# Kernel tuning notes

Measured on AMD Instinct MI355X. Metric: run time of the kernel, lower is better.

The kernel has to match this reference:

```python
"""Hybrid decoder trunk: 4 pre-RMSNorm residual layers followed by a final RMSNorm.

Even layers: sliding-window GQA with per-head attention sinks (mixer A) and native sparse
attention with compressed / selected / sliding branches (mixer B) run as parallel head groups
behind ONE combined input projection and ONE output projection (outputs concatenated over heads).
Odd layers: forgetting attention (FoX) over all heads.
Every layer: squared-ReLU MLP channel mixer. A and B logits carry a T5 relative-position bias
from one table shared by all layers; FoX heads use only their forget-gate decay.

Input  x: (BATCH, SEQ, D_MODEL) float32.  Output: (BATCH, SEQ, D_MODEL).
"""
import math
import jax, jax.numpy as jnp
from jax import lax
import numpy as np

D_MODEL = 2048
BATCH = 4
SEQ = 4096
DEPTH = 4

HEAD_DIM = 64
N_MIX_HEADS = D_MODEL // HEAD_DIM
A_Q_HEADS = N_MIX_HEADS // 2
A_KV_HEADS = A_Q_HEADS // 4
A_WINDOW = 128
B_Q_HEADS = N_MIX_HEADS - A_Q_HEADS
B_KV_HEADS = 2
NSA_CMP_LEN = 32
NSA_CMP_STRIDE = 16
NSA_CMP_HIDDEN = 4 * HEAD_DIM
NSA_SEL_LEN = 64
NSA_TOP_N = 16
NSA_WINDOW = 512
NSA_FORCE_SCORE = 1.0e4
C_HEADS = N_MIX_HEADS
D_FF = 4 * D_MODEL
REL_BUCKETS = 32
REL_MAX_DIST = 1024
REL_HEADS = A_Q_HEADS + B_Q_HEADS
Q_BLOCK = 128
RMS_EPS = 1e-6
ATTN_SCALE = HEAD_DIM ** -0.5
EVEN_SIZES = (A_Q_HEADS * HEAD_DIM, A_KV_HEADS * HEAD_DIM, A_KV_HEADS * HEAD_DIM, B_Q_HEADS * HEAD_DIM) + (B_KV_HEADS * HEAD_DIM,) * 6 + (3 * B_Q_HEADS,)
EVEN_IN = sum(EVEN_SIZES)
EVEN_MIX = (A_Q_HEADS + B_Q_HEADS) * HEAD_DIM
C_MIX = C_HEADS * HEAD_DIM
ODD_IN = 3 * C_MIX + C_HEADS


def rms_norm(x, g):
    xf = x.astype(jnp.float32)
    y = xf * lax.rsqrt(jnp.mean(xf * xf, axis=-1, keepdims=True) + RMS_EPS)
    return (y * g.astype(jnp.float32)).astype(x.dtype)


def rel_bucket(dist):
    n = jnp.maximum(dist, 0)
    max_exact = REL_BUCKETS // 2
    nf = jnp.maximum(n, 1).astype(jnp.float32)
    large = max_exact + (jnp.log(nf / max_exact) / math.log(REL_MAX_DIST / max_exact) * (REL_BUCKETS - max_exact)).astype(jnp.int32)
    return jnp.where(n < max_exact, n, jnp.minimum(large, REL_BUCKETS - 1))


def head_bias(tab, dist, g, r):
    b = tab[rel_bucket(dist)]
    return jnp.moveaxis(b, -1, 0).reshape(g, r, *dist.shape)


def masked_softmax(s, mask):
    s = jnp.where(mask, s.astype(jnp.float32), -jnp.inf)
    m = jnp.max(s, axis=-1, keepdims=True)
    m = jnp.where(jnp.isfinite(m), m, 0.0)
    e = jnp.exp(s - m)
    return e / jnp.maximum(jnp.sum(e, axis=-1, keepdims=True), 1e-30)


def sink_softmax(s, mask, sink):
    s = jnp.where(mask, s.astype(jnp.float32), -jnp.inf)
    m = jnp.maximum(jnp.max(s, axis=-1, keepdims=True), sink)
    e = jnp.exp(s - m)
    return e / (jnp.sum(e, axis=-1, keepdims=True) + jnp.exp(sink - m))


def swa_sink_attention(q, k, v, sinks, tab):
    B, T = q.shape[0], q.shape[1]
    G, R = A_KV_HEADS, A_Q_HEADS // A_KV_HEADS
    nb = T // Q_BLOCK
    n_prev = -(-A_WINDOW // Q_BLOCK)
    n_keys = (n_prev + 1) * Q_BLOCK

    def band(t):
        tp = jnp.pad(t, ((0, 0), (n_prev * Q_BLOCK, 0), (0, 0), (0, 0)))
        parts = [tp[:, j * Q_BLOCK:j * Q_BLOCK + T].reshape(B, nb, Q_BLOCK, G, HEAD_DIM) for j in range(n_prev + 1)]
        return jnp.concatenate(parts, axis=2)

    kb, vb = band(k), band(v)
    qb = q.reshape(B, nb, Q_BLOCK, G, R, HEAD_DIM)
    kk = jnp.arange(n_keys)
    dist = jnp.arange(Q_BLOCK)[:, None] + n_prev * Q_BLOCK - kk[None, :]
    kpos = jnp.arange(nb)[:, None] * Q_BLOCK - n_prev * Q_BLOCK + kk[None, :]
    mask = ((dist >= 0) & (dist < A_WINDOW))[None] & (kpos >= 0)[:, None, :]
    s = jnp.einsum('bnqgrd,bnkgd->bgrnqk', qb, kb) * ATTN_SCALE
    s = s.astype(jnp.float32) + head_bias(tab, dist, G, R)[:, :, None]
    p = sink_softmax(s, mask, sinks.astype(jnp.float32).reshape(G, R, 1, 1, 1))
    o = jnp.einsum('bgrnqk,bnkgd->bnqgrd', p.astype(v.dtype), vb)
    return o.reshape(B, T, A_Q_HEADS * HEAD_DIM)


def nsa_compress(kv, pe, w1, w2):
    T = kv.shape[1]
    n_cmp = (T - NSA_CMP_LEN) // NSA_CMP_STRIDE + 1
    idx = (jnp.arange(n_cmp) * NSA_CMP_STRIDE)[:, None] + jnp.arange(NSA_CMP_LEN)[None, :]
    blocks = kv[:, idx] + pe[None, None, :, None, :]
    hid = jax.nn.gelu(jnp.einsum('bnlgd,ldf->bngf', blocks, w1.reshape(NSA_CMP_LEN, HEAD_DIM, NSA_CMP_HIDDEN)))
    return jnp.einsum('bngf,fd->bngd', hid, w2)


def nsa_attention(q, k_c, v_c, k_s, v_s, k_w, v_w, gates, tab):
    B, T = q.shape[0], q.shape[1]
    G, R = B_KV_HEADS, B_Q_HEADS // B_KV_HEADS
    nb = T // Q_BLOCK
    NC = k_c.shape[1]
    NS = T // NSA_SEL_LEN
    top_n = min(NSA_TOP_N, NS)
    cstart = jnp.arange(NC) * NSA_CMP_STRIDE
    cend = cstart + NSA_CMP_LEN - 1
    sstart = jnp.arange(NS) * NSA_SEL_LEN
    overlap = ((cstart[:, None] < sstart[None, :] + NSA_SEL_LEN) & (cstart[:, None] + NSA_CMP_LEN > sstart[None, :])).astype(jnp.float32)
    tab_g = jnp.transpose(tab.reshape(REL_BUCKETS, G, R), (1, 0, 2))
    g_ids = jnp.arange(G)[None, :, None, None]
    ks_blk = jnp.transpose(k_s.reshape(B, NS, NSA_SEL_LEN, G, HEAD_DIM), (0, 3, 1, 2, 4))
    vs_blk = jnp.transpose(v_s.reshape(B, NS, NSA_SEL_LEN, G, HEAD_DIM), (0, 3, 1, 2, 4))
    kw_pad = jnp.pad(k_w, ((0, 0), (NSA_WINDOW, 0), (0, 0), (0, 0)))
    vw_pad = jnp.pad(v_w, ((0, 0), (NSA_WINDOW, 0), (0, 0), (0, 0)))
    take_blocks = jax.vmap(jax.vmap(lambda blk, ix: blk[ix]))
    q_blocks = jnp.transpose(q.reshape(B, nb, Q_BLOCK, G, R, HEAD_DIM), (1, 0, 2, 3, 4, 5))
    g_blocks = jnp.transpose(gates.reshape(B, nb, Q_BLOCK, G, R, 3), (1, 0, 2, 3, 4, 5))
    blk_ids = jnp.arange(NS)

    def one_block(args):
        i, qb, gb = args
        qpos = i * Q_BLOCK + jnp.arange(Q_BLOCK)
        dc = qpos[:, None] - cend[None, :]
        s_c = jnp.einsum('bqgrd,bcgd->bgrqc', qb, k_c) * ATTN_SCALE
        p_c = masked_softmax(s_c.astype(jnp.float32) + head_bias(tab, dc, G, R), dc >= 0)
        o_c = jnp.einsum('bgrqc,bcgd->bqgrd', p_c.astype(v_c.dtype), v_c)
        imp = jnp.einsum('bgrqc,cs->bgqs', p_c, overlap)
        cur = qpos // NSA_SEL_LEN
        forced = (blk_ids[None, :] == 0) | (blk_ids[None, :] == cur[:, None]) | (blk_ids[None, :] == cur[:, None] - 1)
        future = sstart[None, :] > qpos[:, None]
        imp = jnp.where(future, -jnp.inf, jnp.where(forced, NSA_FORCE_SCORE, imp))
        top_val, top_idx = lax.top_k(imp, top_n)
        n_sel = top_n * NSA_SEL_LEN
        ks = take_blocks(ks_blk, top_idx).reshape(B, G, Q_BLOCK, n_sel, HEAD_DIM)
        vs = take_blocks(vs_blk, top_idx).reshape(B, G, Q_BLOCK, n_sel, HEAD_DIM)
        kpos_s = (top_idx[..., None] * NSA_SEL_LEN + jnp.arange(NSA_SEL_LEN)).reshape(B, G, Q_BLOCK, n_sel)
        ds = qpos[None, None, :, None] - kpos_s
        mask_s = jnp.repeat(jnp.isfinite(top_val), NSA_SEL_LEN, axis=-1) & (ds >= 0)
        bias_s = jnp.moveaxis(tab_g[g_ids, rel_bucket(ds)], -1, 2)
        s_s = jnp.einsum('bqgrd,bgqkd->bgrqk', qb, ks) * ATTN_SCALE
        p_s = masked_softmax(s_s.astype(jnp.float32) + bias_s, mask_s[:, :, None])
        o_s = jnp.einsum('bgrqk,bgqkd->bqgrd', p_s.astype(vs.dtype), vs)
        kw = lax.dynamic_slice_in_dim(kw_pad, i * Q_BLOCK, Q_BLOCK + NSA_WINDOW, axis=1)
        vw = lax.dynamic_slice_in_dim(vw_pad, i * Q_BLOCK, Q_BLOCK + NSA_WINDOW, axis=1)
        kpos_w = i * Q_BLOCK - NSA_WINDOW + jnp.arange(Q_BLOCK + NSA_WINDOW)
        dw = qpos[:, None] - kpos_w[None, :]
        mask_w = (dw >= 0) & (dw < NSA_WINDOW) & (kpos_w >= 0)[None, :]
        s_w = jnp.einsum('bqgrd,bkgd->bgrqk', qb, kw) * ATTN_SCALE
        p_w = masked_softmax(s_w.astype(jnp.float32) + head_bias(tab, dw, G, R), mask_w)
        o_w = jnp.einsum('bgrqk,bkgd->bqgrd', p_w.astype(vw.dtype), vw)
        g = jax.nn.sigmoid(gb.astype(jnp.float32)).astype(qb.dtype)
        o = g[..., 0:1] * o_c + g[..., 1:2] * o_s + g[..., 2:3] * o_w
        return o.reshape(B, Q_BLOCK, B_Q_HEADS * HEAD_DIM)

    out = lax.map(one_block, (jnp.arange(nb), q_blocks, g_blocks))
    return jnp.transpose(out, (1, 0, 2, 3)).reshape(B, T, B_Q_HEADS * HEAD_DIM)


def forgetting_attention(q, k, v, f_logit):
    B, T, H = q.shape[0], q.shape[1], q.shape[2]
    nb = T // Q_BLOCK
    c = jnp.moveaxis(jnp.cumsum(jax.nn.log_sigmoid(f_logit.astype(jnp.float32)), axis=1), 1, 2)
    q_blocks = jnp.transpose(q.reshape(B, nb, Q_BLOCK, H, HEAD_DIM), (1, 0, 2, 3, 4))
    c_blocks = jnp.transpose(c.reshape(B, H, nb, Q_BLOCK), (2, 0, 1, 3))
    kpos = jnp.arange(T)

    def one_block(args):
        i, qb, cq = args
        qpos = i * Q_BLOCK + jnp.arange(Q_BLOCK)
        s = jnp.einsum('bqhd,bkhd->bhqk', qb, k).astype(jnp.float32) * ATTN_SCALE
        s = s + cq[..., None] - c[:, :, None, :]
        p = masked_softmax(s, kpos[None, :] <= qpos[:, None])
        return jnp.einsum('bhqk,bkhd->bqhd', p.astype(v.dtype), v)

    out = lax.map(one_block, (jnp.arange(nb), q_blocks, c_blocks))
    return jnp.transpose(out, (1, 0, 2, 3, 4)).reshape(B, T, H * HEAD_DIM)


def even_mixer(h, w_in, w_out, sinks, pe_k, pe_v, ck_w1, ck_w2, cv_w1, cv_w2, rel_bias):
    B, T = h.shape[0], h.shape[1]
    splits = [int(s) for s in np.cumsum(EVEN_SIZES)[:-1]]
    qa, ka, va, qb, kc, vc, ksl, vsl, kwn, vwn, gt = jnp.split(h @ w_in, splits, axis=-1)
    heads = lambda t, n: t.reshape(B, T, n, HEAD_DIM)
    a_out = swa_sink_attention(heads(qa, A_Q_HEADS), heads(ka, A_KV_HEADS), heads(va, A_KV_HEADS), sinks, rel_bias[:, :A_Q_HEADS])
    k_cmp = nsa_compress(heads(kc, B_KV_HEADS), pe_k, ck_w1, ck_w2)
    v_cmp = nsa_compress(heads(vc, B_KV_HEADS), pe_v, cv_w1, cv_w2)
    b_out = nsa_attention(heads(qb, B_Q_HEADS), k_cmp, v_cmp, heads(ksl, B_KV_HEADS), heads(vsl, B_KV_HEADS), heads(kwn, B_KV_HEADS), heads(vwn, B_KV_HEADS), gt, rel_bias[:, A_Q_HEADS:])
    return jnp.concatenate([a_out, b_out], axis=-1) @ w_out


def odd_mixer(h, w_in, w_out, f_bias):
    B, T = h.shape[0], h.shape[1]
    q, k, v, f = jnp.split(h @ w_in, [C_MIX, 2 * C_MIX, 3 * C_MIX], axis=-1)
    heads = lambda t: t.reshape(B, T, C_HEADS, HEAD_DIM)
    return forgetting_attention(heads(q), heads(k), heads(v), f + f_bias) @ w_out


def setup_inputs(seed: int = 0) -> dict:
    key = jax.random.key(seed)
    ks = jax.random.split(key, 20)
    ne = (DEPTH + 1) // 2
    no = DEPTH // 2
    nrm = lambda k, shape, scale: jax.random.normal(k, shape, jnp.float32) * scale
    flat_cmp = NSA_CMP_LEN * HEAD_DIM
    return {
        'x': nrm(ks[0], (BATCH, SEQ, D_MODEL), 1.0),
        'rel_bias': nrm(ks[1], (REL_BUCKETS, REL_HEADS), 0.3),
        'norm_mix': 1.0 + nrm(ks[2], (DEPTH, D_MODEL), 0.05),
        'norm_ffn': 1.0 + nrm(ks[3], (DEPTH, D_MODEL), 0.05),
        'norm_final': 1.0 + nrm(ks[4], (D_MODEL,), 0.05),
        'w_in_even': nrm(ks[5], (ne, D_MODEL, EVEN_IN), D_MODEL ** -0.5),
        'w_out_even': nrm(ks[6], (ne, EVEN_MIX, D_MODEL), EVEN_MIX ** -0.5),
        'a_sinks': nrm(ks[7], (ne, A_Q_HEADS), 0.5),
        'nsa_pe_k': nrm(ks[8], (ne, NSA_CMP_LEN, HEAD_DIM), 0.1),
        'nsa_pe_v': nrm(ks[9], (ne, NSA_CMP_LEN, HEAD_DIM), 0.1),
        'nsa_cmp_k_w1': nrm(ks[10], (ne, flat_cmp, NSA_CMP_HIDDEN), flat_cmp ** -0.5),
        'nsa_cmp_k_w2': nrm(ks[11], (ne, NSA_CMP_HIDDEN, HEAD_DIM), NSA_CMP_HIDDEN ** -0.5),
        'nsa_cmp_v_w1': nrm(ks[12], (ne, flat_cmp, NSA_CMP_HIDDEN), flat_cmp ** -0.5),
        'nsa_cmp_v_w2': nrm(ks[13], (ne, NSA_CMP_HIDDEN, HEAD_DIM), NSA_CMP_HIDDEN ** -0.5),
        'w_in_odd': nrm(ks[14], (no, D_MODEL, ODD_IN), D_MODEL ** -0.5),
        'w_out_odd': nrm(ks[15], (no, C_MIX, D_MODEL), C_MIX ** -0.5),
        'fox_fgate_b': 3.0 + nrm(ks[16], (no, C_HEADS), 0.5),
        'w_ffn_up': nrm(ks[17], (DEPTH, D_MODEL, D_FF), D_MODEL ** -0.5),
        'w_ffn_down': nrm(ks[18], (DEPTH, D_FF, D_MODEL), D_FF ** -0.5),
    }


def reference(x, rel_bias, norm_mix, norm_ffn, norm_final, w_in_even, w_out_even, a_sinks, nsa_pe_k, nsa_pe_v, nsa_cmp_k_w1, nsa_cmp_k_w2, nsa_cmp_v_w1, nsa_cmp_v_w2, w_in_odd, w_out_odd, fox_fgate_b, w_ffn_up, w_ffn_down):
    for layer in range(DEPTH):
        h = rms_norm(x, norm_mix[layer])
        if layer % 2 == 0:
            e = layer // 2
            x = x + even_mixer(h, w_in_even[e], w_out_even[e], a_sinks[e], nsa_pe_k[e], nsa_pe_v[e], nsa_cmp_k_w1[e], nsa_cmp_k_w2[e], nsa_cmp_v_w1[e], nsa_cmp_v_w2[e], rel_bias)
        else:
            o = layer // 2
            x = x + odd_mixer(h, w_in_odd[o], w_out_odd[o], fox_fgate_b[o])
        h = rms_norm(x, norm_ffn[layer])
        u = jax.nn.relu(h @ w_ffn_up[layer])
        x = x + (u * u) @ w_ffn_down[layer]
    return rms_norm(x, norm_final)
```

## Files before the change

### kernel.hip

```cpp
#include <hip/hip_runtime.h>
#include <hip/hip_cooperative_groups.h>
#include <cstdio>
#include <cstdint>
#include <cmath>
namespace cg = cooperative_groups;
__device__ __forceinline__ int mk_ltid() { int t = threadIdx.x; asm volatile("" : "+v"(t)); return t; }
__device__ __forceinline__ int mk_bid() { int t = blockIdx.x; asm volatile("" : "+s"(t)); return t; }
__device__ __forceinline__ int mk_grid() { int t = gridDim.x; asm volatile("" : "+s"(t)); return t; }
namespace pg8 {
#define PG8_LAS __attribute__((address_space(3)))
typedef unsigned short bf16_t;
typedef short bf16x8 __attribute__((ext_vector_type(8)));
typedef float f32x4 __attribute__((ext_vector_type(4)));
typedef unsigned u32x4 __attribute__((ext_vector_type(4)));
constexpr int BM = 256, BK = 64, HALF = 128, HTB = HALF * BK * 2  , STAGE_BYTES = 8 * HTB, NXCD = 8, WGM = 8;

__host__ __device__ __forceinline__ int lds_byte(int r, int c) { const int st = (r >> 4) * 2 + (c >> 5), rr = r & 15, cc = c & 31, ob = rr * 64 + cc * 2; return st * 1024 + (ob ^ (((ob >> 9) & 1) << 5)); }
__host__ __device__ __forceinline__ void stage_rc(int b, int& R, int& C) { const int st = b / 1024, sb = b % 1024, swz = sb ^ (((sb >> 9) & 1) << 5); R = (st >> 1) * 16 + swz / 64; C = (st & 1) * 32 + (swz % 64) / 2; }
__host__ __device__ __forceinline__ int perm32(int rho) { const int n = rho >> 4, i = rho & 15; return 8 * (i >> 2) + 4 * n + (i & 3); }

struct Unit { int pm, pn; };
struct Gemm { const bf16_t* A; const bf16_t* Bt; int M, N, K; };

struct StaticOrder {
    int nM, nN, nwg, G, c;
    __host__ __device__ void init(int M, int N, int G_, int c_) { nM = M / BM; nN = N / BM; nwg = nM * nN; G = G_; c = c_; }
    __host__ __device__ bool next(int i, Unit& u) const {
        const long L = (long)i * G + c; if (L >= nwg) return false;
        int wgid = (int)L; { const int q = nwg / NXCD, r = nwg % NXCD, xcd = wgid % NXCD, off = wgid / NXCD; wgid = (xcd < r ? xcd * (q + 1) : r * (q + 1) + (xcd - r) * q) + off; }
        const int nig = WGM * nN, gid = wgid / nig, fm = gid * WGM, gsz = (nM - fm) < WGM ? (nM - fm) : WGM;
        u.pm = fm + ((wgid % nig) % gsz); u.pn = (wgid % nig) / gsz; return true;
    }
    __device__ __forceinline__ void a_ready(const Unit&) const {}
    __device__ __forceinline__ void done(const Unit&) const {}
};

__device__ __forceinline__ unsigned cvt_pk_bf16(float lo, float hi) { unsigned r; asm volatile("v_cvt_pk_bf16_f32 %0, %1, %2" : "=v"(r) : "v"(lo), "v"(hi)); return r; }
typedef float f32x2 __attribute__((ext_vector_type(2)));
template <int ACT  > struct EpiBf16 {
    static constexpr bool PERM = true, AFTER_DRAIN = false;
    bf16_t* O; int ldc;
    __device__ __forceinline__ void operator()(const f32x4 (&acc)[2][2][4][2], const Unit& u, int wr, int wc, int fr, int fq) const {
        const int row0 = u.pm * BM + wr * 64 + fr; const int col0 = u.pn * BM + wc * 32 + 8 * fq;
#pragma unroll
        for (int ai = 0; ai < 2; ++ai)
#pragma unroll
            for (int m = 0; m < 4; ++m) { bf16_t* rowp = O + (size_t)(row0 + ai * HALF + m * 16) * ldc + col0;
#pragma unroll
                for (int bj = 0; bj < 2; ++bj) { f32x4 v0 = acc[ai][bj][m][0], v1 = acc[ai][bj][m][1];
                    if (ACT == 2) {
#pragma unroll
                        for (int e = 0; e < 4; ++e) { float a = v0[e] > 0.f ? v0[e] : 0.f; v0[e] = a * a; float b = v1[e] > 0.f ? v1[e] : 0.f; v1[e] = b * b; } }
                    u32x4 w; w.x = cvt_pk_bf16(v0[0], v0[1]); w.y = cvt_pk_bf16(v0[2], v0[3]); w.z = cvt_pk_bf16(v1[0], v1[1]); w.w = cvt_pk_bf16(v1[2], v1[3]);
                    *(u32x4*)(rowp + bj * HALF) = w; } }
    }
};
struct EpiRes {
    static constexpr bool PERM = false, AFTER_DRAIN = false;
    const float* base; float* out; int ldc;
    __device__ __forceinline__ void operator()(const f32x4 (&acc)[2][2][4][2], const Unit& u, int wr, int wc, int fr, int fq) const {
        const int row0 = u.pm * BM + wr * 64 + fr; const int col0 = u.pn * BM + wc * 32 + 4 * fq;
#pragma unroll
        for (int ai = 0; ai < 2; ++ai)
#pragma unroll
            for (int m = 0; m < 4; ++m) { const size_t off = (size_t)(row0 + ai * HALF + m * 16) * ldc + col0;
#pragma unroll
                for (int bj = 0; bj < 2; ++bj)
#pragma unroll
                    for (int n = 0; n < 2; ++n) { const f32x4 b = *(const f32x4*)(base + off + bj * HALF + n * 16); *(f32x4*)(out + off + bj * HALF + n * 16) = b + acc[ai][bj][m][n]; } }
    }
};
template <class Epi, class Sched, bool ALIGN_EPI = false, bool SP2 = false>
__device__ __forceinline__ void gemm_phase(PG8_LAS unsigned char* lds, const Gemm g, const Sched& S, const Epi& E) {
    const int tid = mk_ltid(), wid = __builtin_amdgcn_readfirstlane(tid >> 6), lane = tid & 63, wr = wid >> 2, wc = wid & 3, fr = lane & 15, fq = lane >> 4;
    const int K = g.K, nt = K / BK;
    unsigned voffA[2], voffB[2];
#pragma unroll
    for (int i = 0; i < 2; ++i) { int R, C; stage_rc(tid * 16 + i * 8192, R, C); const int Rb = Epi::PERM ? ((R & ~31) + perm32(R & 31)) : R;
        voffA[i] = (unsigned)(R * K + C) * 2u; voffB[i] = (unsigned)(Rb * K + C) * 2u; }
    const size_t kstep = (size_t)(BK * 2);
    const size_t hstep = (size_t)HALF * K * 2;
    const size_t tstep = 2 * hstep;
    const unsigned ldsw = (unsigned)wid * 1024u;
    const int aoff = lds_byte(wr * 64 + fr, fq * 8), boff = lds_byte(wc * 32 + fr, fq * 8);
#define PG8_SA(b, h) (((b) * 2 + (h)) * HTB)
#define PG8_SB(b, h) ((4 + (b) * 2 + (h)) * HTB)
#define PG8_STAGE(bufoff, gbase, voff) do { _Pragma("unroll") for (int _i = 0; _i < 2; ++_i) \
        __builtin_amdgcn_global_load_lds((const unsigned*)((const char*)(gbase) + (voff)[_i]), (PG8_LAS unsigned*)(lds + (bufoff) + ldsw + _i * 8192), 16, 0, 0); } while (0)
#define PG8_LDA(dst, b, h) do { _Pragma("unroll") for (int m = 0; m < 4; ++m) _Pragma("unroll") for (int k = 0; k < 2; ++k) dst[m][k] = *(const PG8_LAS bf16x8*)(lds + PG8_SA(b, h) + aoff + m * 2048 + k * 1024); } while (0)
#define PG8_LDB(dst, b, h) do { _Pragma("unroll") for (int n = 0; n < 2; ++n) _Pragma("unroll") for (int k = 0; k < 2; ++k) dst[n][k] = *(const PG8_LAS bf16x8*)(lds + PG8_SB(b, h) + boff + n * 2048 + k * 1024); } while (0)
#define PG8_MMA(ai, bj, At, Bt) do { __builtin_amdgcn_s_setprio(1); _Pragma("unroll") for (int m = 0; m < 4; ++m) _Pragma("unroll") for (int n = 0; n < 2; ++n) _Pragma("unroll") for (int k = 0; k < 2; ++k) \
        acc[ai][bj][m][n] = __builtin_amdgcn_mfma_f32_16x16x32_bf16(Bt[n][k], At[m][k], acc[ai][bj][m][n], 0, 0, 0); __builtin_amdgcn_s_setprio(0); } while (0)
#define PG8_WAIT_V(n) asm volatile("s_waitcnt vmcnt(" #n ")" ::: "memory")
#define PG8_WAIT_L(n) asm volatile("s_waitcnt lgkmcnt(" #n ")" ::: "memory")
#define PG8_BAR __builtin_amdgcn_s_barrier()
#define PG8_SCHED __builtin_amdgcn_sched_barrier(0)
    Unit cur, nxt; int ui = 0;
    if (!S.next(0, cur)) return;
    f32x4 acc[2][2][4][2];
#pragma unroll
    for (int a = 0; a < 2; ++a)
#pragma unroll
        for (int b = 0; b < 2; ++b)
#pragma unroll
            for (int m = 0; m < 4; ++m)
#pragma unroll
                for (int n = 0; n < 2; ++n) acc[a][b][m][n] = (f32x4){0.f, 0.f, 0.f, 0.f};
    bf16x8 At[4][2], B0[2][2], B1[2][2];
    const char* cA = (const char*)g.A + (size_t)cur.pm * tstep; const char* cB = (const char*)g.Bt + (size_t)cur.pn * tstep;
    S.a_ready(cur);
    if constexpr (SP2) {
        PG8_STAGE(PG8_SB(0, 0), cB, voffB); PG8_STAGE(PG8_SB(0, 1), cB + hstep, voffB); PG8_STAGE(PG8_SA(0, 0), cA, voffA); PG8_STAGE(PG8_SA(0, 1), cA + hstep, voffA);
        if (wr == 1) PG8_BAR;
        PG8_WAIT_V(2); PG8_BAR;
        PG8_STAGE(PG8_SB(1, 0), cB + kstep, voffB); PG8_STAGE(PG8_SA(1, 0), cA + kstep, voffA); PG8_STAGE(PG8_SB(1, 1), cB + hstep + kstep, voffB);
        PG8_WAIT_V(6); PG8_BAR;
    } else {
        PG8_STAGE(PG8_SB(0, 0), cB, voffB); PG8_STAGE(PG8_SA(0, 0), cA, voffA); PG8_STAGE(PG8_SB(0, 1), cB + hstep, voffB); PG8_STAGE(PG8_SA(0, 1), cA + hstep, voffA);
        if (wr == 1) PG8_BAR;
        PG8_WAIT_V(4); PG8_BAR;
        PG8_STAGE(PG8_SB(1, 0), cB + kstep, voffB); PG8_STAGE(PG8_SA(1, 0), cA + kstep, voffA); PG8_STAGE(PG8_SB(1, 1), cB + hstep + kstep, voffB);
        PG8_WAIT_V(6); PG8_BAR;
    }
    for (;;) {
        const bool has_next = S.next(ui + 1, nxt);
        const char* nA = has_next ? (const char*)g.A + (size_t)nxt.pm * tstep : cA; const char* nB = has_next ? (const char*)g.Bt + (size_t)nxt.pn * tstep : cB;
        for (int t = 0; t < nt; t += 2) {
            const bool last = (t == nt - 2);
            const char* a1 = cA + (size_t)(t + 1) * kstep;
            const char* a2 = last ? nA : cA + (size_t)(t + 2) * kstep; const char* b2 = last ? nB : cB + (size_t)(t + 2) * kstep;
            const char* a3 = a2 + kstep; const char* b3 = b2 + kstep;
            if (last && has_next) S.a_ready(nxt);
            if constexpr (SP2) {
            PG8_LDB(B0, 0, 0); PG8_LDB(B1, 0, 1); PG8_SCHED; PG8_LDA(At, 0, 0); PG8_STAGE(PG8_SA(1, 1), a1 + hstep, voffA);
            PG8_WAIT_V(8); PG8_WAIT_L(0); PG8_BAR; PG8_MMA(0, 0, At, B0); PG8_MMA(0, 1, At, B1); PG8_BAR; PG8_SCHED;
            PG8_LDA(At, 0, 1); PG8_STAGE(PG8_SB(0, 0), b2, voffB); PG8_STAGE(PG8_SB(0, 1), b2 + hstep, voffB); PG8_STAGE(PG8_SA(0, 0), a2, voffA);
            PG8_WAIT_V(8); PG8_WAIT_L(0); PG8_BAR; PG8_MMA(1, 0, At, B0); PG8_MMA(1, 1, At, B1); PG8_BAR; PG8_SCHED;
            PG8_LDB(B0, 1, 0); PG8_LDB(B1, 1, 1); PG8_SCHED; PG8_LDA(At, 1, 0); PG8_STAGE(PG8_SA(0, 1), a2 + hstep, voffA);
            PG8_WAIT_V(8); PG8_WAIT_L(0); PG8_BAR; PG8_MMA(0, 0, At, B0); PG8_MMA(0, 1, At, B1); PG8_BAR; PG8_SCHED;
            PG8_LDA(At, 1, 1); PG8_STAGE(PG8_SB(1, 0), b3, voffB); PG8_STAGE(PG8_SB(1, 1), b3 + hstep, voffB); PG8_STAGE(PG8_SA(1, 0), a3, voffA);
            PG8_WAIT_V(8); PG8_WAIT_L(0); PG8_BAR; PG8_MMA(1, 0, At, B0); PG8_MMA(1, 1, At, B1); PG8_BAR; PG8_SCHED;
            } else {
            PG8_LDB(B0, 0, 0); PG8_SCHED; PG8_LDA(At, 0, 0); PG8_STAGE(PG8_SA(1, 1), a1 + hstep, voffA);
            PG8_WAIT_L(8); PG8_BAR; PG8_WAIT_L(0); PG8_MMA(0, 0, At, B0); PG8_BAR; PG8_SCHED;
            PG8_LDB(B1, 0, 1); PG8_STAGE(PG8_SB(0, 0), b2, voffB);
            PG8_BAR; PG8_WAIT_L(0); PG8_MMA(0, 1, At, B1); PG8_BAR;
            PG8_LDA(At, 0, 1); PG8_STAGE(PG8_SA(0, 0), a2, voffA);
            PG8_BAR; PG8_WAIT_L(0); PG8_MMA(1, 0, At, B0); PG8_BAR; PG8_SCHED;
            PG8_STAGE(PG8_SB(0, 1), b2 + hstep, voffB);
            PG8_WAIT_V(6); PG8_BAR; PG8_MMA(1, 1, At, B1); PG8_BAR;
            PG8_LDB(B0, 1, 0); PG8_SCHED; PG8_LDA(At, 1, 0); PG8_STAGE(PG8_SA(0, 1), a2 + hstep, voffA);
            PG8_WAIT_L(8); PG8_BAR; PG8_WAIT_L(0); PG8_MMA(0, 0, At, B0); PG8_BAR; PG8_SCHED;
            PG8_LDB(B1, 1, 1); PG8_STAGE(PG8_SB(1, 0), b3, voffB);
            PG8_BAR; PG8_WAIT_L(0); PG8_MMA(0, 1, At, B1); PG8_BAR;
            PG8_LDA(At, 1, 1); PG8_STAGE(PG8_SA(1, 0), a3, voffA);
            PG8_BAR; PG8_WAIT_L(0); PG8_MMA(1, 0, At, B0); PG8_BAR; PG8_SCHED;
            PG8_STAGE(PG8_SB(1, 1), b3 + hstep, voffB);
            PG8_WAIT_V(6); PG8_BAR; PG8_MMA(1, 1, At, B1); PG8_BAR;
            }
        }
        if constexpr (ALIGN_EPI) { if (wr == 0) PG8_BAR; }
        if constexpr (!Epi::AFTER_DRAIN) { E(acc, cur, wr, wc, fr, fq); S.done(cur); }
        if (!has_next) break;
#pragma unroll
        for (int a = 0; a < 2; ++a)
#pragma unroll
            for (int b = 0; b < 2; ++b)
#pragma unroll
                for (int m = 0; m < 4; ++m)
#pragma unroll
                    for (int n = 0; n < 2; ++n) acc[a][b][m][n] = (f32x4){0.f, 0.f, 0.f, 0.f};
        cur = nxt; cA = nA; cB = nB; ++ui;
        if constexpr (ALIGN_EPI) { if (wr == 1) PG8_BAR; }
    }
    PG8_WAIT_V(0);
    if constexpr (!ALIGN_EPI) { if (wr == 0) PG8_BAR; }
    PG8_BAR;
    if constexpr (Epi::AFTER_DRAIN) { E.fused(acc, cur, wr, wc, fr, fq, lds, wid, lane); S.done(cur); }
#undef PG8_SA
#undef PG8_SB
#undef PG8_STAGE
#undef PG8_LDA
#undef PG8_LDB
#undef PG8_MMA
#undef PG8_WAIT_V
#undef PG8_WAIT_L
#undef PG8_BAR
#undef PG8_SCHED
}
}

#define LAS __attribute__((address_space(3)))
typedef unsigned short bf16_t;
typedef short v8s __attribute__((ext_vector_type(8)));
typedef short v4s __attribute__((ext_vector_type(4)));
typedef float v4f __attribute__((ext_vector_type(4)));
typedef float v16f __attribute__((ext_vector_type(16)));
typedef unsigned v4u __attribute__((ext_vector_type(4)));
typedef unsigned v2u __attribute__((ext_vector_type(2)));

constexpr int DM = 2048, NB = 4, SEQ = 4096, MTOK = NB * SEQ, DFF = 8192;
constexpr int EVEN_IN = 3376, EVEN_PAD = 3584, ODD_IN = 6176, ODD_PAD = 6400;
constexpr int E_QA = 0, E_KA = 1024, E_VA = 1280, E_QB = 1536, E_KC = 2560, E_VC = 2688, E_KS = 2816, E_VS = 2944, E_KW = 3072, E_VW = 3200, E_GT = 3328;
constexpr int O_Q = 0, O_K = 2048, O_V = 4096, O_F = 6144;
constexpr float LOG2E = 1.4426950408889634f;
constexpr float C1 = 0.125f * LOG2E;
constexpr float RMS_EPS = 1e-6f;

constexpr size_t MiB = 1u << 20;
constexpr size_t WS_WUP = 16 * MiB, WS_WDN = 144 * MiB, WS_WIE = 272 * MiB, WS_WIO = 300 * MiB, WS_WOE = 350 * MiB, WS_WOO = 366 * MiB;
constexpr size_t WS_CW1 = 382 * MiB, WS_CW2 = 386 * MiB, WS_KCMP = 387 * MiB, WS_VCMP = 387 * MiB + 512 * 1024, WS_C = 388 * MiB;
constexpr size_t WS_XN = 392 * MiB, WS_QKV = 456 * MiB, WS_AO = 656 * MiB, WS_H = 456 * MiB, WS_END = 720 * MiB;

constexpr int KP = 144, VP = 144, TILEB = 64 * 144;
constexpr int LDS_BYTES = 160 * 1024;

struct Args { const float* in[19]; float* out; unsigned char* ws; };
__device__ __forceinline__ const unsigned char __attribute__((address_space(4)))* karg_base() {
    const unsigned char __attribute__((address_space(4)))* kp = (const unsigned char __attribute__((address_space(4)))*)__builtin_amdgcn_kernarg_segment_ptr();
    asm volatile("" : "+s"(kp)); return kp; }
__device__ __forceinline__ const float* arg_in(int i) { return *(const float* const __attribute__((address_space(4)))*)(karg_base() + 8 * i); }
__device__ __forceinline__ float* arg_out() { return *(float* const __attribute__((address_space(4)))*)(karg_base() + 8 * 19); }
__device__ __forceinline__ unsigned char* arg_ws() { return *(unsigned char* const __attribute__((address_space(4)))*)(karg_base() + 8 * 20); }

__device__ __forceinline__ unsigned pkbf(float lo, float hi) {
    typedef float f2 __attribute__((ext_vector_type(2))); typedef __bf16 b2 __attribute__((ext_vector_type(2)));
    f2 v = {lo, hi}; b2 b = __builtin_convertvector(v, b2); return __builtin_bit_cast(unsigned, b);
}
__device__ __forceinline__ float bf2f(unsigned short u) { return __uint_as_float(((unsigned)u) << 16); }
__device__ __forceinline__ float ex2(float x) { return __builtin_amdgcn_exp2f(x); }
__device__ __forceinline__ void lds_add(LAS unsigned* p, unsigned v) { (void)__hip_atomic_fetch_add(p, v, __ATOMIC_RELAXED, __HIP_MEMORY_SCOPE_WORKGROUP); }
__device__ __forceinline__ void lds_or(LAS unsigned* p, unsigned v) { (void)__hip_atomic_fetch_or(p, v, __ATOMIC_RELAXED, __HIP_MEMORY_SCOPE_WORKGROUP); }
__device__ __forceinline__ int crow(int r, int hi) { return (r & 3) + 8 * (r >> 2) + 4 * hi; }
__device__ __forceinline__ v16f mfma32(v8s a, v8s b, v16f c) { return __builtin_amdgcn_mfma_f32_32x32x16_bf16(a, b, c, 0, 0, 0); }
__device__ __forceinline__ float wave_sum(float v) {
#pragma unroll
    for (int o = 1; o < 64; o <<= 1) v += __shfl_xor(v, o);
    return v;
}

__device__ __forceinline__ void tr_load(float (&v)[32], const float* W, int K, int N, int item, int lane) {
    const int nblk = (N + 31) / 32, kb = item / nblk, nb = item - kb * nblk, k0 = 64 * kb, n0 = 32 * nb;
    const int nn = n0 + (lane & 31); const bool ok = nn < N;
    const float* p = W + (size_t)(k0 + (lane >> 5)) * N + (ok ? nn : 0);
#pragma unroll
    for (int i = 0; i < 32; ++i) { const float x = p[(size_t)(2 * i) * N]; v[i] = ok ? x : 0.f; }
}
__device__ __forceinline__ void tr_put(const float (&v)[32], LAS float* scr, int lane) {
#pragma unroll
    for (int i = 0; i < 32; ++i) scr[(2 * i + (lane >> 5)) * 33 + (lane & 31)] = v[i];
}
__device__ __forceinline__ void tr_store(bf16_t* WT, int K, int N, LAS float* scr, int item, int lane) {
    const int nblk = (N + 31) / 32, kb = item / nblk, nb = item - kb * nblk, k0 = 64 * kb, n0 = 32 * nb;
    const int c = lane & 7;
#pragma unroll
    for (int j = 0; j < 4; ++j) { const int n = (lane >> 3) + 8 * j; const LAS float* s = scr + (8 * c) * 33 + n;
        v4u o; o.x = pkbf(s[0 * 33], s[1 * 33]); o.y = pkbf(s[2 * 33], s[3 * 33]); o.z = pkbf(s[4 * 33], s[5 * 33]); o.w = pkbf(s[6 * 33], s[7 * 33]);
        *(v4u*)(WT + (size_t)(n0 + n) * K + k0 + 8 * c) = o; }
}

__device__ __forceinline__ void prologue_phase(LAS unsigned char* lds) {
    const int tid = mk_ltid(), lane = tid & 63, wave = __builtin_amdgcn_readfirstlane(tid >> 6);
    LAS float* scr = (LAS float*)(lds + wave * 16384);
    const int gw = mk_bid() * 8 + wave, NGW = mk_grid() * 8;
    for (int mi = 0; mi < 24; ++mi) {
        unsigned char* ws = arg_ws();
        const float* W; int K, N; bf16_t* WT;
        if (mi < 4) { W = arg_in(17) + (size_t)mi * DM * DFF; K = DM; N = DFF; WT = (bf16_t*)(ws + WS_WUP) + (size_t)mi * DFF * DM; }
        else if (mi < 8) { const int L = mi - 4; W = arg_in(18) + (size_t)L * DFF * DM; K = DFF; N = DM; WT = (bf16_t*)(ws + WS_WDN) + (size_t)L * DM * DFF; }
        else if (mi < 10) { const int e = mi - 8; W = arg_in(5) + (size_t)e * DM * EVEN_IN; K = DM; N = EVEN_IN; WT = (bf16_t*)(ws + WS_WIE) + (size_t)e * EVEN_PAD * DM; }
        else if (mi < 12) { const int e = mi - 10; W = arg_in(14) + (size_t)e * DM * ODD_IN; K = DM; N = ODD_IN; WT = (bf16_t*)(ws + WS_WIO) + (size_t)e * ODD_PAD * DM; }
        else if (mi < 14) { const int e = mi - 12; W = arg_in(6) + (size_t)e * DM * DM; K = DM; N = DM; WT = (bf16_t*)(ws + WS_WOE) + (size_t)e * DM * DM; }
        else if (mi < 16) { const int e = mi - 14; W = arg_in(15) + (size_t)e * DM * DM; K = DM; N = DM; WT = (bf16_t*)(ws + WS_WOO) + (size_t)e * DM * DM; }
        else if (mi < 20) { const int e = (mi - 16) & 1, kv = (mi - 16) >> 1; W = arg_in(kv ? 12 : 10) + (size_t)e * 2048 * 256; K = 2048; N = 256; WT = (bf16_t*)(ws + WS_CW1) + (size_t)(e * 2 + kv) * 256 * 2048; }
        else { const int e = (mi - 20) & 1, kv = (mi - 20) >> 1; W = arg_in(kv ? 13 : 11) + (size_t)e * 256 * 64; K = 256; N = 64; WT = (bf16_t*)(ws + WS_CW2) + (size_t)(e * 2 + kv) * 64 * 256; }
        const int nitems = (K / 64) * ((N + 31) / 32);
        float v[32];
        int it = gw;
        if (it < nitems) tr_load(v, W, K, N, it, lane);
        while (it < nitems) {
            tr_put(v, scr, lane);
            const int nx = it + NGW;
            if (nx < nitems) tr_load(v, W, K, N, nx, lane);
            asm volatile("s_waitcnt lgkmcnt(0)" ::: "memory");
            tr_store(WT, K, N, scr, it, lane);
            asm volatile("s_waitcnt lgkmcnt(0)" ::: "memory");
            it = nx;
        }
    }
}

__device__ __forceinline__ void norm_phase(const float* X, const float* g, bf16_t* XN, float* OUTF) {
    const int tid = mk_ltid(), lane = tid & 63, wave = tid >> 6;
    const int gw = mk_bid() * 8 + wave, NGW = mk_grid() * 8;
    v4f gv[8];
#pragma unroll
    for (int j = 0; j < 8; ++j) gv[j] = *((const v4f*)g + lane + 64 * j);
    for (int m = gw; m < MTOK; m += NGW) {
        const v4f* xr = (const v4f*)(X + (size_t)m * DM) + lane;
        v4f v[8]; float s = 0.f;
#pragma unroll
        for (int j = 0; j < 8; ++j) { v[j] = xr[64 * j]; s += (v[j].x * v[j].x + v[j].y * v[j].y) + (v[j].z * v[j].z + v[j].w * v[j].w); }
        const float r = 1.0f / sqrtf(wave_sum(s) * (1.f / DM) + RMS_EPS);
        if (OUTF) {
            v4f* o = (v4f*)(OUTF + (size_t)m * DM) + lane;
#pragma unroll
            for (int j = 0; j < 8; ++j) o[64 * j] = v[j] * r * gv[j];
        } else {
            v2u* o = (v2u*)(XN + (size_t)m * DM) + lane;
#pragma unroll
            for (int j = 0; j < 8; ++j) { const v4f y = v[j] * r * gv[j]; v2u w; w.x = pkbf(y.x, y.y); w.y = pkbf(y.z, y.w); o[64 * j] = w; }
        }
    }
}

__device__ __forceinline__ void qk_tile(const LAS unsigned char* Kt, const v8s (&qf)[4], v16f& p0, v16f& p1, int r32, int hi) {
    const LAS unsigned char* kb = Kt + r32 * KP + hi * 16;
    v16f z;
#pragma unroll
    for (int r = 0; r < 16; ++r) z[r] = 0.f;
    p0 = z; p1 = z;
#pragma unroll
    for (int s = 0; s < 4; ++s) {
        const v8s a0 = *(const LAS v8s*)(kb + s * 32);
        const v8s a1 = *(const LAS v8s*)(kb + 32 * KP + s * 32);
        p0 = mfma32(a0, qf[s], p0); p1 = mfma32(a1, qf[s], p1);
    }
}
__device__ __forceinline__ v4s trrd(const LAS unsigned char* p) { return __builtin_bit_cast(v4s, __builtin_amdgcn_ds_read_tr16_b64_v4i16((LAS v4s*)p)); }
__device__ __forceinline__ void pv_tile(const LAS unsigned char* Vt, const v16f& p0, const v16f& p1, v16f (&oT)[2], int lane) {
    const int hi = lane >> 5;
    v4u w[4];
    w[0] = (v4u){pkbf(p0[0], p0[1]), pkbf(p0[2], p0[3]), pkbf(p0[4], p0[5]), pkbf(p0[6], p0[7])};
    w[1] = (v4u){pkbf(p0[8], p0[9]), pkbf(p0[10], p0[11]), pkbf(p0[12], p0[13]), pkbf(p0[14], p0[15])};
    w[2] = (v4u){pkbf(p1[0], p1[1]), pkbf(p1[2], p1[3]), pkbf(p1[4], p1[5]), pkbf(p1[6], p1[7])};
    w[3] = (v4u){pkbf(p1[8], p1[9]), pkbf(p1[10], p1[11]), pkbf(p1[12], p1[13]), pkbf(p1[14], p1[15])};
    const LAS unsigned char* vb = Vt + (4 * hi + ((lane & 15) >> 2)) * VP + (16 * ((lane >> 4) & 1) + 4 * (lane & 3)) * 2;
#pragma unroll
    for (int dt = 0; dt < 2; ++dt)
#pragma unroll
        for (int ks = 0; ks < 4; ++ks) {
            const int kvb = 16 * (ks & 1) + 32 * (ks >> 1);
            const v4s lo = trrd(vb + kvb * VP + dt * 64), h4 = trrd(vb + (kvb + 8) * VP + dt * 64);
            const v8s af = (v8s){lo[0], lo[1], lo[2], lo[3], h4[0], h4[1], h4[2], h4[3]};
            oT[dt] = mfma32(af, __builtin_bit_cast(v8s, w[ks]), oT[dt]);
        }
}
__device__ __forceinline__ void softmax_step(v16f& p0, v16f& p1, v16f (&oT)[2], float& m, float& l) {
    float mx = fmaxf(p0[0], p1[0]);
#pragma unroll
    for (int r = 1; r < 16; ++r) mx = fmaxf(mx, fmaxf(p0[r], p1[r]));
    mx = fmaxf(mx, __shfl_xor(mx, 32));
    const float mn = fmaxf(m, mx);
    const float mu = (mn == -INFINITY) ? 0.f : mn;
    const float alpha = ex2(m - mu);
    float rs = 0.f;
#pragma unroll
    for (int r = 0; r < 16; ++r) { p0[r] = ex2(p0[r] - mu); p1[r] = ex2(p1[r] - mu); rs += p0[r] + p1[r]; }
    l = l * alpha + rs; m = mn;
#pragma unroll
    for (int r = 0; r < 16; ++r) { oT[0][r] *= alpha; oT[1][r] *= alpha; }
}
__device__ __forceinline__ v4u ld_tile(const bf16_t* base, int row0, int pitch, int tid) { return *(const v4u*)(base + (size_t)(row0 + (tid >> 3)) * pitch + (tid & 7) * 8); }
__device__ __forceinline__ void st_tile(LAS unsigned char* T, v4u v, int tid) { *(LAS v4u*)(T + (tid >> 3) * KP + (tid & 7) * 16) = v; }
__device__ __forceinline__ void store_o(bf16_t* Orow, const v16f (&o)[2], int hi) {
#pragma unroll
    for (int dt = 0; dt < 2; ++dt)
#pragma unroll
        for (int g = 0; g < 4; ++g) { v2u w; w.x = pkbf(o[dt][4 * g], o[dt][4 * g + 1]); w.y = pkbf(o[dt][4 * g + 2], o[dt][4 * g + 3]);
            *(v2u*)(Orow + dt * 32 + 8 * g + 4 * hi) = w; }
}
__device__ __forceinline__ int rel_bucket(int n) {
    if (n < 16) return n;
    const float v = __log2f((float)n * (1.f / 16.f)) * (16.f / 6.f) + 1e-5f;
    const int b = 16 + (int)v; return b < 31 ? b : 31;
}

__device__ __forceinline__ void cumsum_phase(LAS unsigned char* lds, const bf16_t* QKV, const float* fb, float* CL2) {
    const int tid = mk_ltid(), lane = tid & 63, wave = tid >> 6;
    LAS float* wtot = (LAS float*)lds;
    for (int u = mk_bid(); u < NB * 32; u += mk_grid()) {
        const int b = u >> 5, h = u & 31; const float bias = fb[h];
        float v[8]; float run = 0.f;
#pragma unroll
        for (int i = 0; i < 8; ++i) { const int t = tid * 8 + i; const float x = bf2f(QKV[(size_t)(b * SEQ + t) * ODD_PAD + O_F + h]) + bias;
            const float ls = fminf(x, 0.f) - log1pf(expf(-fabsf(x))); run += ls; v[i] = run; }
        float inc = run;
#pragma unroll
        for (int o = 1; o < 64; o <<= 1) { const float t = __shfl_up(inc, o); if (lane >= o) inc += t; }
        __syncthreads();
        if (lane == 63) wtot[wave] = inc;
        __syncthreads();
        float off = inc - run;
        for (int w2 = 0; w2 < wave; ++w2) off += wtot[w2];
        float* o = CL2 + (size_t)u * SEQ + tid * 8;
#pragma unroll
        for (int i = 0; i < 8; ++i) o[i] = (v[i] + off) * LOG2E;
    }
}

__device__ __forceinline__ void fox_phase(LAS unsigned char* lds, const bf16_t* QKV, const float* CL2, bf16_t* AO) {
    const int tid = mk_ltid(), lane = tid & 63, w = __builtin_amdgcn_readfirstlane(tid >> 6), r32 = lane & 31, hi = lane >> 5;
    LAS unsigned char* KT = lds; LAS unsigned char* VT = lds + 2 * TILEB; LAS float* KB = (LAS float*)(lds + 4 * TILEB);
    for (int j = mk_bid(); j < NB * 32 * 16; j += mk_grid()) {
        const int rr = j >> 7, bh = j & 127, i2 = rr >> 1; int sel = rr & 1; if (i2 & 1) sel ^= 1;
        const int qb = 15 - (2 * i2 + sel), b = bh >> 5, h = bh & 31;
        const int q0 = qb * 256, qw0 = q0 + 32 * w, qpos = qw0 + r32;
        const bf16_t* Qg = QKV + (size_t)(b * SEQ + qpos) * ODD_PAD + O_Q + h * 64 + hi * 8;
        v8s qf[4];
#pragma unroll
        for (int s = 0; s < 4; ++s) qf[s] = *(const v8s*)(Qg + s * 16);
        const bf16_t* Kg = QKV + (size_t)(b * SEQ) * ODD_PAD + O_K + h * 64;
        const bf16_t* Vg = QKV + (size_t)(b * SEQ) * ODD_PAD + O_V + h * 64;
        const float* cl = CL2 + (size_t)(b * 32 + h) * SEQ;
        const int nt = (q0 + 256) / 64;
        v16f oT[2];
#pragma unroll
        for (int r = 0; r < 16; ++r) { oT[0][r] = 0.f; oT[1][r] = 0.f; }
        float m = -INFINITY, l = 0.f;
        __syncthreads();
        v4u kr = ld_tile(Kg, 0, ODD_PAD, tid), vr = ld_tile(Vg, 0, ODD_PAD, tid); float cr = (tid < 64) ? cl[tid] : 0.f;
        for (int t = 0; t < nt; ++t) {
            const int buf = t & 1;
            st_tile(KT + buf * TILEB, kr, tid); st_tile(VT + buf * TILEB, vr, tid); if (tid < 64) KB[buf * 64 + tid] = cr;
            __syncthreads();
            if (t + 1 < nt) { kr = ld_tile(Kg, 64 * (t + 1), ODD_PAD, tid); vr = ld_tile(Vg, 64 * (t + 1), ODD_PAD, tid); if (tid < 64) cr = cl[64 * (t + 1) + tid]; }
            if (64 * t <= qw0 + 31) {
                v16f p0, p1;
                qk_tile(KT + buf * TILEB, qf, p0, p1, r32, hi);
                const bool diag = (64 * t + 63 > qw0);
                const LAS float* kbp = KB + buf * 64 + 4 * hi;
#pragma unroll
                for (int g = 0; g < 4; ++g) {
                    const v4f b0 = *(const LAS v4f*)(kbp + 8 * g), b1 = *(const LAS v4f*)(kbp + 32 + 8 * g);
#pragma unroll
                    for (int e = 0; e < 4; ++e) { const int r = 4 * g + e; const int kv = 64 * t + 8 * g + 4 * hi + e;
                        float s0 = p0[r] * C1 - b0[e], s1 = p1[r] * C1 - b1[e];
                        if (diag) { if (kv > qpos) s0 = -INFINITY; if (kv + 32 > qpos) s1 = -INFINITY; }
                        p0[r] = s0; p1[r] = s1; }
                }
                softmax_step(p0, p1, oT, m, l);
                pv_tile(VT + buf * TILEB, p0, p1, oT, lane);
            }
        }
        l += __shfl_xor(l, 32);
        const float inv = 1.f / l;
#pragma unroll
        for (int r = 0; r < 16; ++r) { oT[0][r] *= inv; oT[1][r] *= inv; }
        store_o(AO + (size_t)(b * SEQ + qpos) * DM + h * 64, oT, hi);
    }
}

__device__ __forceinline__ float gelu_tanh(float x) {
    const float u = 0.7978845608028654f * (x + 0.044715f * x * x * x);
    const float t = 1.f - 2.f / (1.f + __expf(2.f * u));
    return 0.5f * x * (1.f + t);
}
__device__ __forceinline__ void compress_unit(LAS unsigned char* lds, int u, const bf16_t* QKV, const float* pe_k, const float* pe_v,
                                              const bf16_t* CW1  , const bf16_t* CW2  , bf16_t* KCMP, bf16_t* VCMP) {
    const int tid = mk_ltid(), lane = tid & 63, w = __builtin_amdgcn_readfirstlane(tid >> 6), r32 = lane & 31, hi = lane >> 5;
    const int kv = u >> 6, b = (u >> 4) & 3, g = (u >> 3) & 1, ch = u & 7;
    const float* pe = kv ? pe_v : pe_k;
    const bf16_t* W1 = CW1 + (size_t)kv * 256 * 2048; const bf16_t* W2 = CW2 + (size_t)kv * 64 * 256;
    bf16_t* OUT = (kv ? VCMP : KCMP) + (size_t)((b * 2 + g) * 256 + ch * 32) * 64;
    const int n = ch * 32 + r32;
    const bf16_t* Ag = QKV + (size_t)(b * SEQ + 16 * n) * EVEN_PAD + (kv ? E_VC : E_KC) + g * 64 + hi * 8;
    const bf16_t* Bg = W1 + (size_t)(32 * w + r32) * 2048 + hi * 8;
    LAS bf16_t* HID = (LAS bf16_t*)lds;
    LAS float* PE = (LAS float*)(lds + 20480);
    v16f acc;
#pragma unroll
    for (int r = 0; r < 16; ++r) acc[r] = 0.f;
    __syncthreads();
    *(LAS v4f*)(PE + tid * 4) = *(const v4f*)(pe + tid * 4);
    __syncthreads();
#pragma unroll 8
    for (int st = 0; st < 128; ++st) {
        const int li = st >> 2, d0 = (st & 3) * 16;
        const v4u ar = *(const v4u*)(Ag + (size_t)li * EVEN_PAD + d0);
        const v4f pa = *(const LAS v4f*)(PE + li * 64 + d0 + hi * 8), pb = *(const LAS v4f*)(PE + li * 64 + d0 + hi * 8 + 4);
        const v8s bfr = *(const v8s*)(Bg + st * 16);
        v4u aw;
        aw.x = pkbf(__uint_as_float(ar.x << 16) + pa.x, __uint_as_float(ar.x & 0xffff0000u) + pa.y);
        aw.y = pkbf(__uint_as_float(ar.y << 16) + pa.z, __uint_as_float(ar.y & 0xffff0000u) + pa.w);
        aw.z = pkbf(__uint_as_float(ar.z << 16) + pb.x, __uint_as_float(ar.z & 0xffff0000u) + pb.y);
        aw.w = pkbf(__uint_as_float(ar.w << 16) + pb.z, __uint_as_float(ar.w & 0xffff0000u) + pb.w);
        acc = mfma32(__builtin_bit_cast(v8s, aw), bfr, acc);
    }
#pragma unroll
    for (int r = 0; r < 16; ++r) HID[crow(r, hi) * 264 + 32 * w + r32] = (bf16_t)(pkbf(gelu_tanh(acc[r]), 0.f) & 0xffffu);
    __syncthreads();
    if (w < 2) {
        v16f o;
#pragma unroll
        for (int r = 0; r < 16; ++r) o[r] = 0.f;
        const bf16_t* B2 = W2 + (size_t)(32 * w + r32) * 256 + hi * 8;
#pragma unroll
        for (int st = 0; st < 16; ++st) {
            const v8s af = *(const LAS v8s*)(HID + r32 * 264 + st * 16 + hi * 8);
            const v8s bfr = *(const v8s*)(B2 + st * 16);
            o = mfma32(af, bfr, o);
        }
#pragma unroll
        for (int r = 0; r < 16; ++r) { const int nl = crow(r, hi); const bool valid = (ch * 32 + nl) < 255;
            OUT[(size_t)nl * 64 + 32 * w + r32] = valid ? (bf16_t)(pkbf(o[r], 0.f) & 0xffffu) : (bf16_t)0; }
    }
}

__device__ __forceinline__ void swa_unit(LAS unsigned char* lds, int u, const bf16_t* QKV, const float* relb, const float* sinks, bf16_t* AO) {
    const int tid = mk_ltid(), lane = tid & 63, w = __builtin_amdgcn_readfirstlane(tid >> 6), r32 = lane & 31, hi = lane >> 5;
    LAS unsigned char* KT = lds; LAS unsigned char* VT = lds + 2 * TILEB; LAS float* TB = (LAS float*)(lds + 4 * TILEB);
    const int qblk = u >> 4, b = (u >> 2) & 3, g = u & 3;
    const int hq = 4 * g + (w >> 1), q0 = 64 * qblk, qw0 = q0 + 32 * (w & 1), qpos = qw0 + r32;
    __syncthreads();
    { const int hh = tid >> 7, d = tid & 127; TB[tid] = relb[rel_bucket(d) * 32 + 4 * g + hh] * LOG2E; }
    const bf16_t* Qg = QKV + (size_t)(b * SEQ + qpos) * EVEN_PAD + E_QA + hq * 64 + hi * 8;
    v8s qf[4];
#pragma unroll
    for (int s = 0; s < 4; ++s) qf[s] = *(const v8s*)(Qg + s * 16);
    const bf16_t* Kg = QKV + (size_t)(b * SEQ) * EVEN_PAD + E_KA + g * 64;
    const bf16_t* Vg = QKV + (size_t)(b * SEQ) * EVEN_PAD + E_VA + g * 64;
    const int t1 = qblk, t0 = (qblk >= 2) ? qblk - 2 : 0;
    v16f oT[2];
#pragma unroll
    for (int r = 0; r < 16; ++r) { oT[0][r] = 0.f; oT[1][r] = 0.f; }
    float m = -INFINITY, l = 0.f;
    const LAS float* tb = TB + (w >> 1) * 128;
    v4u kr = ld_tile(Kg, 64 * t0, EVEN_PAD, tid), vr = ld_tile(Vg, 64 * t0, EVEN_PAD, tid);
    for (int t = t0; t <= t1; ++t) {
        const int buf = t & 1;
        st_tile(KT + buf * TILEB, kr, tid); st_tile(VT + buf * TILEB, vr, tid);
        __syncthreads();
        if (t + 1 <= t1) { kr = ld_tile(Kg, 64 * (t + 1), EVEN_PAD, tid); vr = ld_tile(Vg, 64 * (t + 1), EVEN_PAD, tid); }
        if (64 * t + 63 >= qw0 - 127 && 64 * t <= qw0 + 31) {
            v16f p0, p1;
            qk_tile(KT + buf * TILEB, qf, p0, p1, r32, hi);
#pragma unroll
            for (int r = 0; r < 16; ++r) {
                const int d0 = qpos - (64 * t + crow(r, hi)), d1 = d0 - 32;
                const float s0 = p0[r] * C1 + tb[d0 & 127], s1 = p1[r] * C1 + tb[d1 & 127];
                p0[r] = (d0 >= 0 && d0 < 128) ? s0 : -INFINITY; p1[r] = (d1 >= 0 && d1 < 128) ? s1 : -INFINITY;
            }
            softmax_step(p0, p1, oT, m, l);
            pv_tile(VT + buf * TILEB, p0, p1, oT, lane);
        }
    }
    l += __shfl_xor(l, 32);
    const float sk = sinks[hq] * LOG2E;
    const float mf = fmaxf(m, sk);
    const float a = ex2(m - mf);
    const float inv = a / (l * a + ex2(sk - mf));
#pragma unroll
    for (int r = 0; r < 16; ++r) { oT[0][r] *= inv; oT[1][r] *= inv; }
    store_o(AO + (size_t)(b * SEQ + qpos) * DM + hq * 64, oT, hi);
}

__device__ __forceinline__ void evenA_phase(LAS unsigned char* lds, const bf16_t* QKV, const float* relb, const float* sinks, const float* pe_k, const float* pe_v,
                                            const bf16_t* CW1, const bf16_t* CW2, bf16_t* KCMP, bf16_t* VCMP, bf16_t* AO) {
    for (int u = mk_bid(); u < 128 + 1024; u += mk_grid()) {
        if (u < 128) compress_unit(lds, u, QKV, pe_k, pe_v, CW1, CW2, KCMP, VCMP);
        else swa_unit(lds, u - 128, QKV, relb, sinks, AO);
    }
}

constexpr int NSA_TBS = 1028;
constexpr int NSA_OFF_TB = 4 * TILEB, NSA_OFF_IMP = NSA_OFF_TB + 8 * NSA_TBS * 4, NSA_OFF_SEL = NSA_OFF_IMP + 32 * 64 * 4, NSA_OFF_UNI = NSA_OFF_SEL + 32 * 8;

__device__ __forceinline__ void nsa_phase(LAS unsigned char* lds, const bf16_t* QKV, const float* relb, const bf16_t* KCMP, const bf16_t* VCMP, bf16_t* AO) {
    const int tid = mk_ltid(), lane = tid & 63, w = __builtin_amdgcn_readfirstlane(tid >> 6), r32 = lane & 31, hi = lane >> 5;
    LAS unsigned char* KT = lds; LAS unsigned char* VT = lds + 2 * TILEB;
    LAS float* TB = (LAS float*)(lds + NSA_OFF_TB); LAS unsigned* IMP = (LAS unsigned*)(lds + NSA_OFF_IMP);
    LAS unsigned* SEL = (LAS unsigned*)(lds + NSA_OFF_SEL); LAS unsigned* UNI = (LAS unsigned*)(lds + NSA_OFF_UNI);
    const LAS float* tb = TB + w * NSA_TBS;
    int cur_g = -1;
    for (int u = mk_bid(); u < 1024; u += mk_grid()) {
        const int qblk = 127 - (u >> 3), b = (u >> 1) & 3, g = u & 1;
        const int hq = 8 * g + w, q0 = 32 * qblk, qpos = q0 + r32;
        __syncthreads();
        if (g != cur_g) { cur_g = g;
            for (int i = tid; i < 8 * 1025; i += 512) { const int hh = i / 1025, d = i - hh * 1025; TB[hh * NSA_TBS + d] = relb[rel_bucket(d) * 32 + 16 + 8 * g + hh] * LOG2E; } }
        for (int i = tid; i < 32 * 64; i += 512) IMP[i] = 0u;
        if (tid < 2) UNI[tid] = 0u;
        const bf16_t* Qrow = QKV + (size_t)(b * SEQ + qpos) * EVEN_PAD;
        v8s qf[4];
#pragma unroll
        for (int s = 0; s < 4; ++s) qf[s] = *(const v8s*)(Qrow + E_QB + hq * 64 + hi * 8 + s * 16);
        float gt[3];
#pragma unroll
        for (int i = 0; i < 3; ++i) gt[i] = 1.f / (1.f + __expf(-bf2f(Qrow[E_GT + hq * 3 + i])));
        v16f ot[2], oT[2];
#pragma unroll
        for (int r = 0; r < 16; ++r) { ot[0][r] = 0.f; ot[1][r] = 0.f; }
        const int bg = b * 2 + g;
        const bf16_t* Kc = KCMP + (size_t)bg * 256 * 64; const bf16_t* Vc = VCMP + (size_t)bg * 256 * 64;
        const int nct = (2 * qblk) / 64 + 1;
        float m = -INFINITY, l = 0.f;
        {
            const int tid = mk_ltid(), lane = tid & 63, r32 = lane & 31, hi = lane >> 5, qpos = q0 + r32; const LAS float* tb = TB + w * NSA_TBS; (void)lane; (void)hi; (void)tb; (void)qpos; (void)r32;
            v4u kr = ld_tile(Kc, 0, 64, tid);
            for (int t = 0; t < nct; ++t) {
                const int buf = t & 1;
                st_tile(KT + buf * TILEB, kr, tid);
                __syncthreads();
                if (t + 1 < nct) kr = ld_tile(Kc, 64 * (t + 1), 64, tid);
                v16f p0, p1;
                qk_tile(KT + buf * TILEB, qf, p0, p1, r32, hi);
                float mx = -INFINITY;
#pragma unroll
                for (int r = 0; r < 16; ++r) {
                    const int c0 = 64 * t + crow(r, hi); const int d0 = qpos - 16 * c0 - 31, d1 = d0 - 512;
                    const float s0 = p0[r] * C1 + tb[min(max(d0, 0), 1024)], s1 = p1[r] * C1 + tb[min(max(d1, 0), 1024)];
                    p0[r] = d0 >= 0 ? s0 : -INFINITY; p1[r] = d1 >= 0 ? s1 : -INFINITY;
                    mx = fmaxf(mx, fmaxf(p0[r], p1[r]));
                }
                mx = fmaxf(mx, __shfl_xor(mx, 32));
                const float mn = fmaxf(m, mx), mu = (mn == -INFINITY) ? 0.f : mn;
                float rs = 0.f;
#pragma unroll
                for (int r = 0; r < 16; ++r) rs += ex2(p0[r] - mu) + ex2(p1[r] - mu);
                l = l * ex2(m - mu) + rs; m = mn;
            }
        }
        l += __shfl_xor(l, 32);
        {
            const int tid = mk_ltid(), lane = tid & 63, r32 = lane & 31, hi = lane >> 5, qpos = q0 + r32; const LAS float* tb = TB + w * NSA_TBS; (void)lane; (void)hi; (void)tb; (void)qpos; (void)r32;
            const float mu = (m == -INFINITY) ? 0.f : m, il = (l > 0.f) ? 1.f / l : 0.f;
#pragma unroll
            for (int r = 0; r < 16; ++r) { oT[0][r] = 0.f; oT[1][r] = 0.f; }
            __syncthreads();
            v4u kr = ld_tile(Kc, 0, 64, tid), vr = ld_tile(Vc, 0, 64, tid);
            for (int t = 0; t < nct; ++t) {
                const int buf = t & 1;
                st_tile(KT + buf * TILEB, kr, tid); st_tile(VT + buf * TILEB, vr, tid);
                __syncthreads();
                if (t + 1 < nct) { kr = ld_tile(Kc, 64 * (t + 1), 64, tid); vr = ld_tile(Vc, 64 * (t + 1), 64, tid); }
                v16f p0, p1;
                qk_tile(KT + buf * TILEB, qf, p0, p1, r32, hi);
#pragma unroll
                for (int r = 0; r < 16; ++r) {
                    const int c0 = 64 * t + crow(r, hi); const int d0 = qpos - 16 * c0 - 31, d1 = d0 - 512;
                    const float s0 = p0[r] * C1 + tb[min(max(d0, 0), 1024)], s1 = p1[r] * C1 + tb[min(max(d1, 0), 1024)];
                    p0[r] = d0 >= 0 ? ex2(s0 - mu) * il : 0.f; p1[r] = d1 >= 0 ? ex2(s1 - mu) * il : 0.f;
                }
#pragma unroll
                for (int gq = 0; gq < 4; ++gq) {
                    const int sb0 = 16 * t + 2 * gq + hi, sb1 = sb0 + 8;
                    const unsigned a0 = (unsigned)(((p0[4 * gq] + p0[4 * gq + 1]) + (p0[4 * gq + 2] + p0[4 * gq + 3])) * 4194304.f + 0.5f);
                    const unsigned a1 = (unsigned)(((p1[4 * gq] + p1[4 * gq + 1]) + (p1[4 * gq + 2] + p1[4 * gq + 3])) * 4194304.f + 0.5f);
                    const unsigned e0 = (unsigned)(p0[4 * gq + 3] * 4194304.f + 0.5f), e1 = (unsigned)(p1[4 * gq + 3] * 4194304.f + 0.5f);
                    lds_add(IMP + r32 * 64 + sb0, a0); lds_add(IMP + r32 * 64 + sb1, a1);
                    lds_add(IMP + r32 * 64 + sb0 + 1, e0); if (sb1 + 1 < 64) lds_add(IMP + r32 * 64 + sb1 + 1, e1);
                }
                pv_tile(VT + buf * TILEB, p0, p1, oT, lane);
            }
#pragma unroll
            for (int r = 0; r < 16; ++r) { ot[0][r] += gt[0] * oT[0][r]; ot[1][r] += gt[0] * oT[1][r]; }
        }
        __syncthreads();
#pragma unroll 1
        for (int i = 0; i < 4; ++i) {
            const int lane = mk_ltid() & 63;
            const int qi = 4 * w + i, qp = q0 + qi, cur = qp >> 6;
            const unsigned v = IMP[qi * 64 + lane];
            const bool fut = lane > cur, forced = (lane == 0) || (lane == cur) || (lane == cur - 1);
            const unsigned key = ((fut ? 0u : (forced ? 0x3ffffffu : min(v + 1u, 0x3fffffeu))) << 6) | (unsigned)(63 - lane);
            int cnt = 0;
#pragma unroll
            for (int jj = 0; jj < 64; ++jj) { const unsigned kj = (unsigned)__builtin_amdgcn_readlane((int)key, jj); cnt += (kj > key) ? 1 : 0; }
            const unsigned long long msk = __ballot(!fut && cnt < 16);
            if (lane == 0) { SEL[2 * qi] = (unsigned)msk; SEL[2 * qi + 1] = (unsigned)(msk >> 32); lds_or(UNI, (unsigned)msk); lds_or(UNI + 1, (unsigned)(msk >> 32)); }
        }
        __syncthreads();
        unsigned long long uni = ((unsigned long long)__builtin_amdgcn_readfirstlane((int)UNI[1]) << 32) | (unsigned)__builtin_amdgcn_readfirstlane((int)UNI[0]);
        {
            const int tid = mk_ltid(), lane = tid & 63, r32 = lane & 31, hi = lane >> 5, qpos = q0 + r32; const LAS float* tb = TB + w * NSA_TBS; (void)lane; (void)hi; (void)tb; (void)qpos; (void)r32;
            const unsigned mlo = SEL[2 * r32], mhi = SEL[2 * r32 + 1];
            const bf16_t* Kg = QKV + (size_t)(b * SEQ) * EVEN_PAD + E_KS + g * 64; const bf16_t* Vg = QKV + (size_t)(b * SEQ) * EVEN_PAD + E_VS + g * 64;
#pragma unroll
            for (int r = 0; r < 16; ++r) { oT[0][r] = 0.f; oT[1][r] = 0.f; }
            m = -INFINITY; l = 0.f;
            int t = __builtin_ctzll(uni); uni &= uni - 1;
            v4u kr = ld_tile(Kg, 64 * t, EVEN_PAD, tid), vr = ld_tile(Vg, 64 * t, EVEN_PAD, tid);
            int it = 0;
            for (;;) {
                const int buf = it & 1; ++it;
                st_tile(KT + buf * TILEB, kr, tid); st_tile(VT + buf * TILEB, vr, tid);
                __syncthreads();
                const int tn = uni ? __builtin_ctzll(uni) : -1; uni &= uni - 1;
                if (tn >= 0) { kr = ld_tile(Kg, 64 * tn, EVEN_PAD, tid); vr = ld_tile(Vg, 64 * tn, EVEN_PAD, tid); }
                const bool mine = ((t < 32 ? (mlo >> t) : (mhi >> (t - 32))) & 1u) != 0u;
                v16f p0, p1;
                qk_tile(KT + buf * TILEB, qf, p0, p1, r32, hi);
#pragma unroll
                for (int r = 0; r < 16; ++r) {
                    const int d0 = qpos - (64 * t + crow(r, hi)), d1 = d0 - 32;
                    const float s0 = p0[r] * C1 + tb[min(max(d0, 0), 1024)], s1 = p1[r] * C1 + tb[min(max(d1, 0), 1024)];
                    p0[r] = (mine && d0 >= 0) ? s0 : -INFINITY; p1[r] = (mine && d1 >= 0) ? s1 : -INFINITY;
                }
                softmax_step(p0, p1, oT, m, l);
                pv_tile(VT + buf * TILEB, p0, p1, oT, lane);
                if (tn < 0) break;
                t = tn;
            }
            l += __shfl_xor(l, 32);
            const float sc = (l > 0.f) ? gt[1] / l : 0.f;
#pragma unroll
            for (int r = 0; r < 16; ++r) { ot[0][r] += sc * oT[0][r]; ot[1][r] += sc * oT[1][r]; }
        }
        {
            const int tid = mk_ltid(), lane = tid & 63, r32 = lane & 31, hi = lane >> 5, qpos = q0 + r32; const LAS float* tb = TB + w * NSA_TBS; (void)lane; (void)hi; (void)tb; (void)qpos; (void)r32;
            const bf16_t* Kg = QKV + (size_t)(b * SEQ) * EVEN_PAD + E_KW + g * 64; const bf16_t* Vg = QKV + (size_t)(b * SEQ) * EVEN_PAD + E_VW + g * 64;
#pragma unroll
            for (int r = 0; r < 16; ++r) { oT[0][r] = 0.f; oT[1][r] = 0.f; }
            m = -INFINITY; l = 0.f;
            const int t1 = (q0 + 31) >> 6, t0 = (q0 >= 511) ? ((q0 - 511) >> 6) : 0;
            __syncthreads();
            v4u kr = ld_tile(Kg, 64 * t0, EVEN_PAD, tid), vr = ld_tile(Vg, 64 * t0, EVEN_PAD, tid);
            for (int t = t0; t <= t1; ++t) {
                const int buf = t & 1;
                st_tile(KT + buf * TILEB, kr, tid); st_tile(VT + buf * TILEB, vr, tid);
                __syncthreads();
                if (t + 1 <= t1) { kr = ld_tile(Kg, 64 * (t + 1), EVEN_PAD, tid); vr = ld_tile(Vg, 64 * (t + 1), EVEN_PAD, tid); }
                v16f p0, p1;
                qk_tile(KT + buf * TILEB, qf, p0, p1, r32, hi);
#pragma unroll
                for (int r = 0; r < 16; ++r) {
                    const int d0 = qpos - (64 * t + crow(r, hi)), d1 = d0 - 32;
                    const float s0 = p0[r] * C1 + tb[min(max(d0, 0), 1024)], s1 = p1[r] * C1 + tb[min(max(d1, 0), 1024)];
                    p0[r] = (d0 >= 0 && d0 < 512) ? s0 : -INFINITY; p1[r] = (d1 >= 0 && d1 < 512) ? s1 : -INFINITY;
                }
                softmax_step(p0, p1, oT, m, l);
                pv_tile(VT + buf * TILEB, p0, p1, oT, lane);
            }
            l += __shfl_xor(l, 32);
            const float sc = (l > 0.f) ? gt[2] / l : 0.f;
#pragma unroll
            for (int r = 0; r < 16; ++r) { ot[0][r] += sc * oT[0][r]; ot[1][r] += sc * oT[1][r]; }
        }
        { const int tid = mk_ltid(), lane = tid & 63, r32 = lane & 31, hi = lane >> 5, qpos = q0 + r32; const LAS float* tb = TB + w * NSA_TBS; (void)lane; (void)hi; (void)tb; (void)qpos; (void)r32; store_o(AO + (size_t)(b * SEQ + qpos) * DM + 1024 + hq * 64, ot, hi); }
    }
}

__global__ void __launch_bounds__(512, 2) fwd_mega(Args a_unused) {
    extern __shared__ __attribute__((aligned(16))) unsigned char lds_raw[];
    LAS unsigned char* lds = (LAS unsigned char*)lds_raw;
    cg::grid_group grid = cg::this_grid();
#define WSP(off) (arg_ws() + (off))
    prologue_phase(lds);
#ifdef DUP_PRO
    prologue_phase(lds);
#endif
    norm_phase(arg_in(0), arg_in(2), (bf16_t*)WSP(WS_XN), nullptr);
    grid.sync();
#pragma unroll 1
    for (int L = 0; L < 4; ++L) {
        const int e = L >> 1;
        if ((L & 1) == 0) {
            { pg8::Gemm gm{(const bf16_t*)WSP(WS_XN), (const bf16_t*)WSP(WS_WIE) + (size_t)e * EVEN_PAD * DM, MTOK, EVEN_PAD, DM}; pg8::StaticOrder S; S.init(MTOK, EVEN_PAD, mk_grid(), mk_bid());
              pg8::EpiBf16<0> E{(bf16_t*)WSP(WS_QKV), EVEN_PAD}; pg8::gemm_phase<pg8::EpiBf16<0>, pg8::StaticOrder, true, true>(lds, gm, S, E); }
            grid.sync();
            evenA_phase(lds, (const bf16_t*)WSP(WS_QKV), arg_in(1), arg_in(7) + e * 16, arg_in(8) + e * 2048, arg_in(9) + e * 2048,
                        (const bf16_t*)WSP(WS_CW1) + (size_t)e * 2 * 256 * 2048, (const bf16_t*)WSP(WS_CW2) + (size_t)e * 2 * 64 * 256, (bf16_t*)WSP(WS_KCMP), (bf16_t*)WSP(WS_VCMP), (bf16_t*)WSP(WS_AO));
            grid.sync();
#ifdef DUP_EVENA
            evenA_phase(lds, (const bf16_t*)WSP(WS_QKV), arg_in(1), arg_in(7) + e * 16, arg_in(8) + e * 2048, arg_in(9) + e * 2048,
                        (const bf16_t*)WSP(WS_CW1) + (size_t)e * 2 * 256 * 2048, (const bf16_t*)WSP(WS_CW2) + (size_t)e * 2 * 64 * 256, (bf16_t*)WSP(WS_KCMP), (bf16_t*)WSP(WS_VCMP), (bf16_t*)WSP(WS_AO));
            grid.sync();
#endif
            nsa_phase(lds, (const bf16_t*)WSP(WS_QKV), arg_in(1), (const bf16_t*)WSP(WS_KCMP), (const bf16_t*)WSP(WS_VCMP), (bf16_t*)WSP(WS_AO));
            grid.sync();
#ifdef DUP_NSA
            nsa_phase(lds, (const bf16_t*)WSP(WS_QKV), arg_in(1), (const bf16_t*)WSP(WS_KCMP), (const bf16_t*)WSP(WS_VCMP), (bf16_t*)WSP(WS_AO));
            grid.sync();
#endif
            { pg8::Gemm gm{(const bf16_t*)WSP(WS_AO), (const bf16_t*)WSP(WS_WOE) + (size_t)e * DM * DM, MTOK, DM, DM}; pg8::StaticOrder S; S.init(MTOK, DM, mk_grid(), mk_bid());
              pg8::EpiRes E{(L == 0) ? arg_in(0) : (const float*)arg_out(), arg_out(), DM}; pg8::gemm_phase<pg8::EpiRes, pg8::StaticOrder, true, true>(lds, gm, S, E); }
        } else {
            { pg8::Gemm gm{(const bf16_t*)WSP(WS_XN), (const bf16_t*)WSP(WS_WIO) + (size_t)e * ODD_PAD * DM, MTOK, ODD_PAD, DM}; pg8::StaticOrder S; S.init(MTOK, ODD_PAD, mk_grid(), mk_bid());
              pg8::EpiBf16<0> E{(bf16_t*)WSP(WS_QKV), ODD_PAD}; pg8::gemm_phase<pg8::EpiBf16<0>, pg8::StaticOrder, true, true>(lds, gm, S, E); }
            grid.sync();
            cumsum_phase(lds, (const bf16_t*)WSP(WS_QKV), arg_in(16) + e * 32, (float*)WSP(WS_C));
            grid.sync();
            fox_phase(lds, (const bf16_t*)WSP(WS_QKV), (const float*)WSP(WS_C), (bf16_t*)WSP(WS_AO));
            grid.sync();
#ifdef DUP_FOX
            fox_phase(lds, (const bf16_t*)WSP(WS_QKV), (const float*)WSP(WS_C), (bf16_t*)WSP(WS_AO));
            grid.sync();
#endif
            { pg8::Gemm gm{(const bf16_t*)WSP(WS_AO), (const bf16_t*)WSP(WS_WOO) + (size_t)e * DM * DM, MTOK, DM, DM}; pg8::StaticOrder S; S.init(MTOK, DM, mk_grid(), mk_bid());
              pg8::EpiRes E{(const float*)arg_out(), arg_out(), DM}; pg8::gemm_phase<pg8::EpiRes, pg8::StaticOrder, true, true>(lds, gm, S, E); }
        }
        grid.sync();
        norm_phase(arg_out(), arg_in(3) + L * DM, (bf16_t*)WSP(WS_XN), nullptr);
#ifdef DUP_NORM
        norm_phase(arg_out(), arg_in(3) + L * DM, (bf16_t*)WSP(WS_XN), nullptr);
#endif
        grid.sync();
        { pg8::Gemm gm{(const bf16_t*)WSP(WS_XN), (const bf16_t*)WSP(WS_WUP) + (size_t)L * DFF * DM, MTOK, DFF, DM}; pg8::StaticOrder S; S.init(MTOK, DFF, mk_grid(), mk_bid());
          pg8::EpiBf16<2> E{(bf16_t*)WSP(WS_H), DFF}; pg8::gemm_phase<pg8::EpiBf16<2>, pg8::StaticOrder, true, true>(lds, gm, S, E); }
        grid.sync();
#ifdef DUP_UP
        { pg8::Gemm gm{(const bf16_t*)WSP(WS_XN), (const bf16_t*)WSP(WS_WUP) + (size_t)L * DFF * DM, MTOK, DFF, DM}; pg8::StaticOrder S; S.init(MTOK, DFF, mk_grid(), mk_bid());
          pg8::EpiBf16<2> E{(bf16_t*)WSP(WS_H), DFF}; pg8::gemm_phase<pg8::EpiBf16<2>, pg8::StaticOrder, true, true>(lds, gm, S, E); }
        grid.sync();
#endif
        { pg8::Gemm gm{(const bf16_t*)WSP(WS_H), (const bf16_t*)WSP(WS_WDN) + (size_t)L * DM * DFF, MTOK, DM, DFF}; pg8::StaticOrder S; S.init(MTOK, DM, mk_grid(), mk_bid());
          pg8::EpiRes E{(const float*)arg_out(), arg_out(), DM}; pg8::gemm_phase<pg8::EpiRes, pg8::StaticOrder, true, true>(lds, gm, S, E); }
        grid.sync();
#ifdef DUP_NORM
        if (L < 3) norm_phase(arg_out(), arg_in(2) + (L + 1) * DM, (bf16_t*)WSP(WS_XN), nullptr);
#endif
        if (L < 3) { norm_phase(arg_out(), arg_in(2) + (L + 1) * DM, (bf16_t*)WSP(WS_XN), nullptr); grid.sync(); }
        else norm_phase(arg_out(), arg_in(4), nullptr, arg_out());
    }
#undef WSP
}

extern "C" void kernel_launch(void* const* d_in, const int* in_sizes, int n_in, void* d_out, int out_size, void* d_ws, size_t ws_size, hipStream_t stream) {
    static int grid = 0;
    if (grid == 0) {
        if (n_in != 19 || out_size != MTOK * DM || ws_size < WS_END) { fprintf(stderr, "kernel_launch: unexpected shapes (n_in %d out %d ws %zu)\n", n_in, out_size, ws_size); grid = -1; return; }
        int dev = 0, cus = 0, per_cu = 0;
        (void)hipGetDevice(&dev);
        (void)hipDeviceGetAttribute(&cus, hipDeviceAttributeMultiprocessorCount, dev);
        (void)hipFuncSetAttribute((const void*)fwd_mega, hipFuncAttributeMaxDynamicSharedMemorySize, LDS_BYTES);
        (void)hipOccupancyMaxActiveBlocksPerMultiprocessor(&per_cu, (const void*)fwd_mega, 512, LDS_BYTES);
        if (per_cu < 1) per_cu = 1;
        grid = cus * per_cu;
        fprintf(stderr, "kernel_launch: grid %d (cus %d x %d)\n", grid, cus, per_cu);
    }
    if (grid < 0) return;
    Args a{};
    for (int i = 0; i < 19; ++i) a.in[i] = (const float*)d_in[i];
    a.out = (float*)d_out; a.ws = (unsigned char*)d_ws;
    void* args[] = {&a};
    hipError_t e = hipLaunchCooperativeKernel((void*)fwd_mega, dim3(grid), dim3(512), args, LDS_BYTES, stream);
    if (e != hipSuccess) fprintf(stderr, "cooperative launch failed: %s (grid %d)\n", hipGetErrorString(e), grid);
}
```

Baseline: 9.055 ms.

## Unify attention loops into a triple-buffered software-pipelined engine with lazy rescale

Replaces the separate double-buffered K/V loops in FoX, sliding-window, and NSA selected/window branches with one templated attn_engine. The engine uses three LDS buffers and overlaps the next tile's QK MFMA with the current tile's softmax and PV. V tiles get a split-half layout. The softmax now skips the output rescale when no row max grows, and folds masking into padded bias tables so per-element branches go away. The change adds LDS pressure and register pressure from the two live score tiles, and it reorganizes the NSA compressed-branch gating.

```diff
diff --git a/kernel.hip b/kernel.hip
--- a/kernel.hip
+++ b/kernel.hip
@@ -314,6 +314,10 @@
     }
 }
 
+constexpr int KTB = 64 * KP, VHB = 4096 + 64, VTB = 2 * VHB;
+constexpr int ATT_K = 0, ATT_V = 3 * KTB, ATT_AUX = ATT_V + 3 * VTB, ATT_END = ATT_AUX + 3 * 64 * 4 + 128;
+static_assert(ATT_END == 53504, "attention LDS map");
+
 __device__ __forceinline__ void qk_tile(const LAS unsigned char* Kt, const v8s (&qf)[4], v16f& p0, v16f& p1, int r32, int hi) {
     const LAS unsigned char* kb = Kt + r32 * KP + hi * 16;
     v16f z;
@@ -335,34 +339,42 @@
     w[1] = (v4u){pkbf(p0[8], p0[9]), pkbf(p0[10], p0[11]), pkbf(p0[12], p0[13]), pkbf(p0[14], p0[15])};
     w[2] = (v4u){pkbf(p1[0], p1[1]), pkbf(p1[2], p1[3]), pkbf(p1[4], p1[5]), pkbf(p1[6], p1[7])};
     w[3] = (v4u){pkbf(p1[8], p1[9]), pkbf(p1[10], p1[11]), pkbf(p1[12], p1[13]), pkbf(p1[14], p1[15])};
-    const LAS unsigned char* vb = Vt + (4 * hi + ((lane & 15) >> 2)) * VP + (16 * ((lane >> 4) & 1) + 4 * (lane & 3)) * 2;
+    const LAS unsigned char* vb = Vt + (4 * hi + ((lane & 15) >> 2)) * 64 + (16 * ((lane >> 4) & 1) + 4 * (lane & 3)) * 2;
 #pragma unroll
     for (int dt = 0; dt < 2; ++dt)
 #pragma unroll
         for (int ks = 0; ks < 4; ++ks) {
             const int kvb = 16 * (ks & 1) + 32 * (ks >> 1);
-            const v4s lo = trrd(vb + kvb * VP + dt * 64), h4 = trrd(vb + (kvb + 8) * VP + dt * 64);
+            const v4s lo = trrd(vb + dt * VHB + kvb * 64), h4 = trrd(vb + dt * VHB + (kvb + 8) * 64);
             const v8s af = (v8s){lo[0], lo[1], lo[2], lo[3], h4[0], h4[1], h4[2], h4[3]};
             oT[dt] = mfma32(af, __builtin_bit_cast(v8s, w[ks]), oT[dt]);
         }
 }
-__device__ __forceinline__ void softmax_step(v16f& p0, v16f& p1, v16f (&oT)[2], float& m, float& l) {
-    float mx = fmaxf(p0[0], p1[0]);
-#pragma unroll
-    for (int r = 1; r < 16; ++r) mx = fmaxf(mx, fmaxf(p0[r], p1[r]));
+__device__ __forceinline__ float max3f(float a, float b, float c) { return __builtin_fmaxf(__builtin_fmaxf(a, b), c); }
+__device__ __forceinline__ void softmax_step(v16f& p0, v16f& p1, v16f (&oT)[2], float& m, float& l, bool rowok) {
+    float a = max3f(p0[0], p0[1], p1[0]), b = max3f(p0[2], p0[3], p1[1]); a = max3f(a, p1[2], p1[3]);
+#pragma unroll
+    for (int r = 4; r < 16; r += 4) { a = max3f(a, p0[r], p0[r + 1]); b = max3f(b, p0[r + 2], p0[r + 3]); a = max3f(a, p1[r], p1[r + 1]); b = max3f(b, p1[r + 2], p1[r + 3]); }
+    float mx = fmaxf(a, b);
     mx = fmaxf(mx, __shfl_xor(mx, 32));
+    if (!rowok) mx = -INFINITY;
     const float mn = fmaxf(m, mx);
     const float mu = (mn == -INFINITY) ? 0.f : mn;
-    const float alpha = ex2(m - mu);
-    float rs = 0.f;
-#pragma unroll
-    for (int r = 0; r < 16; ++r) { p0[r] = ex2(p0[r] - mu); p1[r] = ex2(p1[r] - mu); rs += p0[r] + p1[r]; }
-    l = l * alpha + rs; m = mn;
-#pragma unroll
-    for (int r = 0; r < 16; ++r) { oT[0][r] *= alpha; oT[1][r] *= alpha; }
+    if (__any(mn > m)) {
+        const float alpha = ex2(m - mu);
+        oT[0] = oT[0] * alpha; oT[1] = oT[1] * alpha; l *= alpha;
+    }
+    const float mue = rowok ? mu : INFINITY;
+    p0 = p0 - mue; p1 = p1 - mue;
+#pragma unroll
+    for (int r = 0; r < 16; ++r) { p0[r] = ex2(p0[r]); p1[r] = ex2(p1[r]); }
+    const v16f s = p0 + p1;
+    l += ((s[0] + s[1]) + (s[2] + s[3])) + ((s[4] + s[5]) + (s[6] + s[7])) + (((s[8] + s[9]) + (s[10] + s[11])) + ((s[12] + s[13]) + (s[14] + s[15])));
+    m = mn;
 }
 __device__ __forceinline__ v4u ld_tile(const bf16_t* base, int row0, int pitch, int tid) { return *(const v4u*)(base + (size_t)(row0 + (tid >> 3)) * pitch + (tid & 7) * 8); }
-__device__ __forceinline__ void st_tile(LAS unsigned char* T, v4u v, int tid) { *(LAS v4u*)(T + (tid >> 3) * KP + (tid & 7) * 16) = v; }
+__device__ __forceinline__ void st_k(LAS unsigned char* T, v4u v, int tid) { *(LAS v4u*)(T + (tid >> 3) * KP + (tid & 7) * 16) = v; }
+__device__ __forceinline__ void st_v(LAS unsigned char* T, v4u v, int tid) { *(LAS v4u*)(T + ((tid >> 2) & 1) * VHB + (tid >> 3) * 64 + (tid & 3) * 16) = v; }
 __device__ __forceinline__ void store_o(bf16_t* Orow, const v16f (&o)[2], int hi) {
 #pragma unroll
     for (int dt = 0; dt < 2; ++dt)
@@ -375,6 +387,47 @@
     const float v = __log2f((float)n * (1.f / 16.f)) * (16.f / 6.f) + 1e-5f;
     const int b = 16 + (int)v; return b < 31 ? b : 31;
 }
+
+template <bool AUX, class Seq, class Sc>
+__device__ __forceinline__ void attn_engine(LAS unsigned char* lds, const bf16_t* Kg, const bf16_t* Vg, int pitch, const float* auxg, Seq seq, const v8s (&qf)[4],
+                                            v16f (&oT)[2], float& m, float& l, const Sc& sc, int tid, int lane) {
+    const int r32 = lane & 31, hi = lane >> 5;
+    int tc = seq.pop(); if (tc < 0) return;
+    int tn = seq.pop(), tnn = (tn >= 0) ? seq.pop() : -1;
+    LAS float* AUXL = (LAS float*)(lds + ATT_AUX);
+    v4u kr = ld_tile(Kg, 64 * tc, pitch, tid), vr = ld_tile(Vg, 64 * tc, pitch, tid); float ar = 0.f;
+    if (AUX && tid < 64) ar = auxg[64 * tc + tid];
+    v4u kr2 = kr, vr2 = vr; float ar2 = 0.f;
+    if (tn >= 0) { kr2 = ld_tile(Kg, 64 * tn, pitch, tid); vr2 = ld_tile(Vg, 64 * tn, pitch, tid); if (AUX && tid < 64) ar2 = auxg[64 * tn + tid]; }
+    __syncthreads();
+    st_k(lds + ATT_K, kr, tid); st_v(lds + ATT_V, vr, tid); if (AUX && tid < 64) AUXL[tid] = ar;
+    if (tn >= 0) { st_k(lds + ATT_K + KTB, kr2, tid); st_v(lds + ATT_V + VTB, vr2, tid); if (AUX && tid < 64) AUXL[64 + tid] = ar2; }
+    if (tnn >= 0) { kr = ld_tile(Kg, 64 * tnn, pitch, tid); vr = ld_tile(Vg, 64 * tnn, pitch, tid); if (AUX && tid < 64) ar = auxg[64 * tnn + tid]; }
+    __syncthreads();
+    v16f a0, a1, b0, b1;
+    int bi = 0;
+    if (sc.active(tc)) { qk_tile(lds + ATT_K, qf, a0, a1, r32, hi); sc.apply(a0, a1, tc, AUXL); }
+#define ATT_STEP(C0, C1, N0, N1) { \
+        __syncthreads(); \
+        const int b2_ = (bi >= 1) ? bi - 1 : 2, b1_ = (bi == 2) ? 0 : bi + 1; int t3_ = -1; \
+        if (tnn >= 0) { st_k(lds + ATT_K + b2_ * KTB, kr, tid); st_v(lds + ATT_V + b2_ * VTB, vr, tid); if (AUX && tid < 64) AUXL[b2_ * 64 + tid] = ar; \
+            t3_ = seq.pop(); \
+            if (t3_ >= 0) { kr = ld_tile(Kg, 64 * t3_, pitch, tid); vr = ld_tile(Vg, 64 * t3_, pitch, tid); if (AUX && tid < 64) ar = auxg[64 * t3_ + tid]; } } \
+        const bool actn_ = (tn >= 0) && sc.active(tn); \
+        if (actn_) qk_tile(lds + ATT_K + b1_ * KTB, qf, N0, N1, r32, hi); \
+        __builtin_amdgcn_sched_barrier(0); \
+        if (sc.active(tc)) { softmax_step(C0, C1, oT, m, l, sc.rowok(tc)); pv_tile(lds + ATT_V + bi * VTB, C0, C1, oT, lane); } \
+        if (actn_) sc.apply(N0, N1, tn, AUXL + b1_ * 64); \
+        tc = tn; tn = tnn; tnn = t3_; bi = b1_; \
+        if (tc < 0) break; }
+    for (;;) {
+        ATT_STEP(a0, a1, b0, b1)
+        ATT_STEP(b0, b1, a0, a1)
+    }
+#undef ATT_STEP
+}
+struct RangeSeq { int cur, last; __device__ __forceinline__ int pop() { const int t = cur; if (t > last) return -1; cur = t + 1; return t; } };
+struct MaskSeq { unsigned long long rem; __device__ __forceinline__ int pop() { if (rem == 0ull) return -1; const int t = __builtin_ctzll(rem); rem &= rem - 1ull; return t; } };
 
 __device__ __forceinline__ void cumsum_phase(LAS unsigned char* lds, const bf16_t* QKV, const float* fb, float* CL2) {
     const int tid = mk_ltid(), lane = tid & 63, wave = tid >> 6;
@@ -399,10 +452,32 @@
     }
 }
 
+struct FoxSc {
+    int qw0, qpos, hi;
+    __device__ __forceinline__ bool active(int t) const { return 64 * t <= qw0 + 31; }
+    __device__ __forceinline__ bool rowok(int) const { return true; }
+    __device__ __forceinline__ void apply(v16f& p0, v16f& p1, int t, const LAS float* aux) const {
+        const LAS float* kbp = aux + 4 * hi;
+        v16f c0, c1;
+#pragma unroll
+        for (int g = 0; g < 4; ++g) {
+            const v4f x0 = *(const LAS v4f*)(kbp + 8 * g), x1 = *(const LAS v4f*)(kbp + 32 + 8 * g);
+#pragma unroll
+            for (int e = 0; e < 4; ++e) { c0[4 * g + e] = x0[e]; c1[4 * g + e] = x1[e]; }
+        }
+        p0 = p0 * C1 - c0; p1 = p1 * C1 - c1;
+        if (64 * t + 63 > qw0) {
+#pragma unroll
+            for (int r = 0; r < 16; ++r) { const int kv = 64 * t + crow(r, hi);
+                if (kv > qpos) p0[r] = -INFINITY; if (kv + 32 > qpos) p1[r] = -INFINITY; }
+        }
+    }
+};
+
 __device__ __forceinline__ void fox_phase(LAS unsigned char* lds, const bf16_t* QKV, const float* CL2, bf16_t* AO) {
-    const int tid = mk_ltid(), lane = tid & 63, w = __builtin_amdgcn_readfirstlane(tid >> 6), r32 = lane & 31, hi = lane >> 5;
-    LAS unsigned char* KT = lds; LAS unsigned char* VT = lds + 2 * TILEB; LAS float* KB = (LAS float*)(lds + 4 * TILEB);
+    const int w = __builtin_amdgcn_readfirstlane(mk_ltid() >> 6);
     for (int j = mk_bid(); j < NB * 32 * 16; j += mk_grid()) {
+        const int tid = mk_ltid(), lane = tid & 63, r32 = lane & 31, hi = lane >> 5;
         const int rr = j >> 7, bh = j & 127, i2 = rr >> 1; int sel = rr & 1; if (i2 & 1) sel ^= 1;
         const int qb = 15 - (2 * i2 + sel), b = bh >> 5, h = bh & 31;
         const int q0 = qb * 256, qw0 = q0 + 32 * w, qpos = qw0 + r32;
@@ -412,41 +487,15 @@
         for (int s = 0; s < 4; ++s) qf[s] = *(const v8s*)(Qg + s * 16);
         const bf16_t* Kg = QKV + (size_t)(b * SEQ) * ODD_PAD + O_K + h * 64;
         const bf16_t* Vg = QKV + (size_t)(b * SEQ) * ODD_PAD + O_V + h * 64;
-        const float* cl = CL2 + (size_t)(b * 32 + h) * SEQ;
-        const int nt = (q0 + 256) / 64;
         v16f oT[2];
 #pragma unroll
         for (int r = 0; r < 16; ++r) { oT[0][r] = 0.f; oT[1][r] = 0.f; }
         float m = -INFINITY, l = 0.f;
-        __syncthreads();
-        v4u kr = ld_tile(Kg, 0, ODD_PAD, tid), vr = ld_tile(Vg, 0, ODD_PAD, tid); float cr = (tid < 64) ? cl[tid] : 0.f;
-        for (int t = 0; t < nt; ++t) {
-            const int buf = t & 1;
-            st_tile(KT + buf * TILEB, kr, tid); st_tile(VT + buf * TILEB, vr, tid); if (tid < 64) KB[buf * 64 + tid] = cr;
-            __syncthreads();
-            if (t + 1 < nt) { kr = ld_tile(Kg, 64 * (t + 1), ODD_PAD, tid); vr = ld_tile(Vg, 64 * (t + 1), ODD_PAD, tid); if (tid < 64) cr = cl[64 * (t + 1) + tid]; }
-            if (64 * t <= qw0 + 31) {
-                v16f p0, p1;
-                qk_tile(KT + buf * TILEB, qf, p0, p1, r32, hi);
-                const bool diag = (64 * t + 63 > qw0);
-                const LAS float* kbp = KB + buf * 64 + 4 * hi;
-#pragma unroll
-                for (int g = 0; g < 4; ++g) {
-                    const v4f b0 = *(const LAS v4f*)(kbp + 8 * g), b1 = *(const LAS v4f*)(kbp + 32 + 8 * g);
-#pragma unroll
-                    for (int e = 0; e < 4; ++e) { const int r = 4 * g + e; const int kv = 64 * t + 8 * g + 4 * hi + e;
-                        float s0 = p0[r] * C1 - b0[e], s1 = p1[r] * C1 - b1[e];
-                        if (diag) { if (kv > qpos) s0 = -INFINITY; if (kv + 32 > qpos) s1 = -INFINITY; }
-                        p0[r] = s0; p1[r] = s1; }
-                }
-                softmax_step(p0, p1, oT, m, l);
-                pv_tile(VT + buf * TILEB, p0, p1, oT, lane);
-            }
-        }
+        const FoxSc sc{qw0, qpos, hi};
+        attn_engine<true>(lds, Kg, Vg, ODD_PAD, CL2 + (size_t)(b * 32 + h) * SEQ, RangeSeq{0, (q0 + 256) / 64 - 1}, qf, oT, m, l, sc, tid, lane);
         l += __shfl_xor(l, 32);
         const float inv = 1.f / l;
-#pragma unroll
-        for (int r = 0; r < 16; ++r) { oT[0][r] *= inv; oT[1][r] *= inv; }
+        oT[0] = oT[0] * inv; oT[1] = oT[1] * inv;
         store_o(AO + (size_t)(b * SEQ + qpos) * DM + h * 64, oT, hi);
     }
 }
@@ -507,51 +556,50 @@
     }
 }
 
+template <int NEGPAD>
+struct TabSc {
+    const LAS float* tb;
+    int qpos, hi;
+    __device__ __forceinline__ void apply_tab(v16f& p0, v16f& p1, int t) const {
+        const LAS float* bp = tb + (NEGPAD + qpos - 64 * t - 63 - 4 * hi);
+        v16f c0, c1;
+#pragma unroll
+        for (int r = 0; r < 16; ++r) { c0[r] = bp[63 - ((r & 3) + 8 * (r >> 2))]; c1[r] = bp[31 - ((r & 3) + 8 * (r >> 2))]; }
+        p0 = p0 * C1 + c0; p1 = p1 * C1 + c1;
+    }
+};
+struct SwaSc : TabSc<64> {
+    int qw0;
+    __device__ __forceinline__ bool active(int t) const { return 64 * t + 63 >= qw0 - 127 && 64 * t <= qw0 + 31; }
+    __device__ __forceinline__ bool rowok(int) const { return true; }
+    __device__ __forceinline__ void apply(v16f& p0, v16f& p1, int t, const LAS float*) const { apply_tab(p0, p1, t); }
+};
+
 __device__ __forceinline__ void swa_unit(LAS unsigned char* lds, int u, const bf16_t* QKV, const float* relb, const float* sinks, bf16_t* AO) {
     const int tid = mk_ltid(), lane = tid & 63, w = __builtin_amdgcn_readfirstlane(tid >> 6), r32 = lane & 31, hi = lane >> 5;
-    LAS unsigned char* KT = lds; LAS unsigned char* VT = lds + 2 * TILEB; LAS float* TB = (LAS float*)(lds + 4 * TILEB);
+    LAS float* TB = (LAS float*)(lds + ATT_END);
     const int qblk = u >> 4, b = (u >> 2) & 3, g = u & 3;
     const int hq = 4 * g + (w >> 1), q0 = 64 * qblk, qw0 = q0 + 32 * (w & 1), qpos = qw0 + r32;
     __syncthreads();
-    { const int hh = tid >> 7, d = tid & 127; TB[tid] = relb[rel_bucket(d) * 32 + 4 * g + hh] * LOG2E; }
+    for (int i = tid; i < 1024; i += 512) { const int hh = i >> 8, d = (i & 255) - 64; TB[i] = (d >= 0 && d < 128) ? relb[rel_bucket(d) * 32 + 4 * g + hh] * LOG2E : -INFINITY; }
     const bf16_t* Qg = QKV + (size_t)(b * SEQ + qpos) * EVEN_PAD + E_QA + hq * 64 + hi * 8;
     v8s qf[4];
 #pragma unroll
     for (int s = 0; s < 4; ++s) qf[s] = *(const v8s*)(Qg + s * 16);
     const bf16_t* Kg = QKV + (size_t)(b * SEQ) * EVEN_PAD + E_KA + g * 64;
     const bf16_t* Vg = QKV + (size_t)(b * SEQ) * EVEN_PAD + E_VA + g * 64;
-    const int t1 = qblk, t0 = (qblk >= 2) ? qblk - 2 : 0;
     v16f oT[2];
 #pragma unroll
     for (int r = 0; r < 16; ++r) { oT[0][r] = 0.f; oT[1][r] = 0.f; }
     float m = -INFINITY, l = 0.f;
-    const LAS float* tb = TB + (w >> 1) * 128;
-    v4u kr = ld_tile(Kg, 64 * t0, EVEN_PAD, tid), vr = ld_tile(Vg, 64 * t0, EVEN_PAD, tid);
-    for (int t = t0; t <= t1; ++t) {
-        const int buf = t & 1;
-        st_tile(KT + buf * TILEB, kr, tid); st_tile(VT + buf * TILEB, vr, tid);
-        __syncthreads();
-        if (t + 1 <= t1) { kr = ld_tile(Kg, 64 * (t + 1), EVEN_PAD, tid); vr = ld_tile(Vg, 64 * (t + 1), EVEN_PAD, tid); }
-        if (64 * t + 63 >= qw0 - 127 && 64 * t <= qw0 + 31) {
-            v16f p0, p1;
-            qk_tile(KT + buf * TILEB, qf, p0, p1, r32, hi);
-#pragma unroll
-            for (int r = 0; r < 16; ++r) {
-                const int d0 = qpos - (64 * t + crow(r, hi)), d1 = d0 - 32;
-                const float s0 = p0[r] * C1 + tb[d0 & 127], s1 = p1[r] * C1 + tb[d1 & 127];
-                p0[r] = (d0 >= 0 && d0 < 128) ? s0 : -INFINITY; p1[r] = (d1 >= 0 && d1 < 128) ? s1 : -INFINITY;
-            }
-            softmax_step(p0, p1, oT, m, l);
-            pv_tile(VT + buf * TILEB, p0, p1, oT, lane);
-        }
-    }
+    SwaSc sc; sc.tb = TB + (w >> 1) * 256; sc.qpos = qpos; sc.hi = hi; sc.qw0 = qw0;
+    attn_engine<false>(lds, Kg, Vg, EVEN_PAD, nullptr, RangeSeq{(qblk >= 2) ? qblk - 2 : 0, qblk}, qf, oT, m, l, sc, tid, lane);
     l += __shfl_xor(l, 32);
     const float sk = sinks[hq] * LOG2E;
     const float mf = fmaxf(m, sk);
     const float a = ex2(m - mf);
     const float inv = a / (l * a + ex2(sk - mf));
-#pragma unroll
-    for (int r = 0; r < 16; ++r) { oT[0][r] *= inv; oT[1][r] *= inv; }
+    oT[0] = oT[0] * inv; oT[1] = oT[1] * inv;
     store_o(AO + (size_t)(b * SEQ + qpos) * DM + hq * 64, oT, hi);
 }
 
@@ -563,54 +611,70 @@
     }
 }
 
-constexpr int NSA_TBS = 1028;
-constexpr int NSA_OFF_TB = 4 * TILEB, NSA_OFF_IMP = NSA_OFF_TB + 8 * NSA_TBS * 4, NSA_OFF_SEL = NSA_OFF_IMP + 32 * 64 * 4, NSA_OFF_UNI = NSA_OFF_SEL + 32 * 8;
+constexpr int NSA_TS = 1184, NSA_TW = 704;
+constexpr int NSA_OFF_TS = ATT_END, NSA_OFF_TW = NSA_OFF_TS + 8 * NSA_TS * 4, NSA_OFF_IMP = NSA_OFF_TW + 8 * NSA_TW * 4, NSA_OFF_SEL = NSA_OFF_IMP + 32 * 64 * 4, NSA_OFF_UNI = NSA_OFF_SEL + 32 * 8;
+static_assert(NSA_OFF_UNI + 64 <= LDS_BYTES, "NSA LDS map");
+
+struct NsaSelSc : TabSc<64> {
+    int q0; unsigned mlo, mhi;
+    __device__ __forceinline__ bool active(int) const { return true; }
+    __device__ __forceinline__ bool rowok(int t) const { return ((t < 32 ? (mlo >> t) : (mhi >> (t - 32))) & 1u) != 0u; }
+    __device__ __forceinline__ void apply(v16f& p0, v16f& p1, int t, const LAS float*) const {
+        if (q0 - (64 * t + 63) >= 1024) { const float b31 = tb[64 + 1024]; p0 = p0 * C1 + b31; p1 = p1 * C1 + b31; }
+        else apply_tab(p0, p1, t);
+    }
+};
+struct NsaWinSc : TabSc<64> {
+    __device__ __forceinline__ bool active(int) const { return true; }
+    __device__ __forceinline__ bool rowok(int) const { return true; }
+    __device__ __forceinline__ void apply(v16f& p0, v16f& p1, int t, const LAS float*) const { apply_tab(p0, p1, t); }
+};
 
 __device__ __forceinline__ void nsa_phase(LAS unsigned char* lds, const bf16_t* QKV, const float* relb, const bf16_t* KCMP, const bf16_t* VCMP, bf16_t* AO) {
-    const int tid = mk_ltid(), lane = tid & 63, w = __builtin_amdgcn_readfirstlane(tid >> 6), r32 = lane & 31, hi = lane >> 5;
-    LAS unsigned char* KT = lds; LAS unsigned char* VT = lds + 2 * TILEB;
-    LAS float* TB = (LAS float*)(lds + NSA_OFF_TB); LAS unsigned* IMP = (LAS unsigned*)(lds + NSA_OFF_IMP);
+    const int w = __builtin_amdgcn_readfirstlane(mk_ltid() >> 6);
+    LAS unsigned char* KT = lds + ATT_K; LAS unsigned char* VT = lds + ATT_V;
+    LAS float* TS = (LAS float*)(lds + NSA_OFF_TS); LAS float* TW = (LAS float*)(lds + NSA_OFF_TW); LAS unsigned* IMP = (LAS unsigned*)(lds + NSA_OFF_IMP);
     LAS unsigned* SEL = (LAS unsigned*)(lds + NSA_OFF_SEL); LAS unsigned* UNI = (LAS unsigned*)(lds + NSA_OFF_UNI);
-    const LAS float* tb = TB + w * NSA_TBS;
     int cur_g = -1;
+#define NSA_GATE(i) (1.f / (1.f + __expf(-bf2f(QKV[(size_t)(b * SEQ + qpos) * EVEN_PAD + E_GT + hq * 3 + (i)]))))
     for (int u = mk_bid(); u < 1024; u += mk_grid()) {
         const int qblk = 127 - (u >> 3), b = (u >> 1) & 3, g = u & 1;
-        const int hq = 8 * g + w, q0 = 32 * qblk, qpos = q0 + r32;
-        __syncthreads();
-        if (g != cur_g) { cur_g = g;
-            for (int i = tid; i < 8 * 1025; i += 512) { const int hh = i / 1025, d = i - hh * 1025; TB[hh * NSA_TBS + d] = relb[rel_bucket(d) * 32 + 16 + 8 * g + hh] * LOG2E; } }
-        for (int i = tid; i < 32 * 64; i += 512) IMP[i] = 0u;
-        if (tid < 2) UNI[tid] = 0u;
-        const bf16_t* Qrow = QKV + (size_t)(b * SEQ + qpos) * EVEN_PAD;
-        v8s qf[4];
-#pragma unroll
-        for (int s = 0; s < 4; ++s) qf[s] = *(const v8s*)(Qrow + E_QB + hq * 64 + hi * 8 + s * 16);
-        float gt[3];
-#pragma unroll
-        for (int i = 0; i < 3; ++i) gt[i] = 1.f / (1.f + __expf(-bf2f(Qrow[E_GT + hq * 3 + i])));
-        v16f ot[2], oT[2];
-#pragma unroll
-        for (int r = 0; r < 16; ++r) { ot[0][r] = 0.f; ot[1][r] = 0.f; }
-        const int bg = b * 2 + g;
+        const int hq = 8 * g + w, q0 = 32 * qblk, bg = b * 2 + g;
+        v8s qf[4]; v16f ot[2], oT[2];
+        {
+            const int tid = mk_ltid(), lane = tid & 63, r32 = lane & 31, hi = lane >> 5, qpos = q0 + r32;
+            __syncthreads();
+            if (g != cur_g) { cur_g = g;
+                for (int i = tid; i < 8 * NSA_TS; i += 512) { const int hh = i / NSA_TS, d = i - hh * NSA_TS - 64;
+                    TS[i] = (d >= 0) ? relb[rel_bucket(d < 1024 ? d : 1024) * 32 + 16 + 8 * g + hh] * LOG2E : -INFINITY; }
+                for (int i = tid; i < 8 * NSA_TW; i += 512) { const int hh = i / NSA_TW, d = i - hh * NSA_TW - 64;
+                    TW[i] = (d >= 0 && d < 512) ? relb[rel_bucket(d) * 32 + 16 + 8 * g + hh] * LOG2E : -INFINITY; } }
+            for (int i = tid; i < 32 * 64; i += 512) IMP[i] = 0u;
+            if (tid < 2) UNI[tid] = 0u;
+            const bf16_t* Qrow = QKV + (size_t)(b * SEQ + qpos) * EVEN_PAD;
+#pragma unroll
+            for (int s = 0; s < 4; ++s) qf[s] = *(const v8s*)(Qrow + E_QB + hq * 64 + hi * 8 + s * 16);
+#pragma unroll
+            for (int r = 0; r < 16; ++r) { ot[0][r] = 0.f; ot[1][r] = 0.f; }
+        }
         const bf16_t* Kc = KCMP + (size_t)bg * 256 * 64; const bf16_t* Vc = VCMP + (size_t)bg * 256 * 64;
         const int nct = (2 * qblk) / 64 + 1;
         float m = -INFINITY, l = 0.f;
         {
-            const int tid = mk_ltid(), lane = tid & 63, r32 = lane & 31, hi = lane >> 5, qpos = q0 + r32; const LAS float* tb = TB + w * NSA_TBS; (void)lane; (void)hi; (void)tb; (void)qpos; (void)r32;
+            const int tid = mk_ltid(), lane = tid & 63, r32 = lane & 31, hi = lane >> 5, qpos = q0 + r32; const LAS float* tb = TS + w * NSA_TS + 64;
             v4u kr = ld_tile(Kc, 0, 64, tid);
             for (int t = 0; t < nct; ++t) {
                 const int buf = t & 1;
-                st_tile(KT + buf * TILEB, kr, tid);
+                st_k(KT + buf * KTB, kr, tid);
                 __syncthreads();
                 if (t + 1 < nct) kr = ld_tile(Kc, 64 * (t + 1), 64, tid);
                 v16f p0, p1;
-                qk_tile(KT + buf * TILEB, qf, p0, p1, r32, hi);
+                qk_tile(KT + buf * KTB, qf, p0, p1, r32, hi);
                 float mx = -INFINITY;
 #pragma unroll
                 for (int r = 0; r < 16; ++r) {
                     const int c0 = 64 * t + crow(r, hi); const int d0 = qpos - 16 * c0 - 31, d1 = d0 - 512;
-                    const float s0 = p0[r] * C1 + tb[min(max(d0, 0), 1024)], s1 = p1[r] * C1 + tb[min(max(d1, 0), 1024)];
-                    p0[r] = d0 >= 0 ? s0 : -INFINITY; p1[r] = d1 >= 0 ? s1 : -INFINITY;
+                    p0[r] = p0[r] * C1 + tb[min(max(d0, -1), 1024)]; p1[r] = p1[r] * C1 + tb[min(max(d1, -1), 1024)];
                     mx = fmaxf(mx, fmaxf(p0[r], p1[r]));
                 }
                 mx = fmaxf(mx, __shfl_xor(mx, 32));
@@ -623,24 +687,22 @@
         }
         l += __shfl_xor(l, 32);
         {
-            const int tid = mk_ltid(), lane = tid & 63, r32 = lane & 31, hi = lane >> 5, qpos = q0 + r32; const LAS float* tb = TB + w * NSA_TBS; (void)lane; (void)hi; (void)tb; (void)qpos; (void)r32;
+            const int tid = mk_ltid(), lane = tid & 63, r32 = lane & 31, hi = lane >> 5, qpos = q0 + r32; const LAS float* tb = TS + w * NSA_TS + 64;
             const float mu = (m == -INFINITY) ? 0.f : m, il = (l > 0.f) ? 1.f / l : 0.f;
-#pragma unroll
-            for (int r = 0; r < 16; ++r) { oT[0][r] = 0.f; oT[1][r] = 0.f; }
+            const float gt0 = NSA_GATE(0);
             __syncthreads();
             v4u kr = ld_tile(Kc, 0, 64, tid), vr = ld_tile(Vc, 0, 64, tid);
             for (int t = 0; t < nct; ++t) {
                 const int buf = t & 1;
-                st_tile(KT + buf * TILEB, kr, tid); st_tile(VT + buf * TILEB, vr, tid);
+                st_k(KT + buf * KTB, kr, tid); st_v(VT + buf * VTB, vr, tid);
                 __syncthreads();
                 if (t + 1 < nct) { kr = ld_tile(Kc, 64 * (t + 1), 64, tid); vr = ld_tile(Vc, 64 * (t + 1), 64, tid); }
                 v16f p0, p1;
-                qk_tile(KT + buf * TILEB, qf, p0, p1, r32, hi);
+                qk_tile(KT + buf * KTB, qf, p0, p1, r32, hi);
 #pragma unroll
                 for (int r = 0; r < 16; ++r) {
                     const int c0 = 64 * t + crow(r, hi); const int d0 = qpos - 16 * c0 - 31, d1 = d0 - 512;
-                    const float s0 = p0[r] * C1 + tb[min(max(d0, 0), 1024)], s1 = p1[r] * C1 + tb[min(max(d1, 0), 1024)];
-                    p0[r] = d0 >= 0 ? ex2(s0 - mu) * il : 0.f; p1[r] = d1 >= 0 ? ex2(s1 - mu) * il : 0.f;
+                    p0[r] = ex2(p0[r] * C1 + tb[min(max(d0, -1), 1024)] - mu) * il; p1[r] = ex2(p1[r] * C1 + tb[min(max(d1, -1), 1024)] - mu) * il;
                 }
 #pragma unroll
                 for (int gq = 0; gq < 4; ++gq) {
@@ -651,10 +713,9 @@
                     lds_add(IMP + r32 * 64 + sb0, a0); lds_add(IMP + r32 * 64 + sb1, a1);
                     lds_add(IMP + r32 * 64 + sb0 + 1, e0); if (sb1 + 1 < 64) lds_add(IMP + r32 * 64 + sb1 + 1, e1);
                 }
-                pv_tile(VT + buf * TILEB, p0, p1, oT, lane);
+                p0 = p0 * gt0; p1 = p1 * gt0;
+                pv_tile(VT + buf * VTB, p0, p1, ot, lane);
             }
-#pragma unroll
-            for (int r = 0; r < 16; ++r) { ot[0][r] += gt[0] * oT[0][r]; ot[1][r] += gt[0] * oT[1][r]; }
         }
         __syncthreads();
 #pragma unroll 1
@@ -671,73 +732,32 @@
             if (lane == 0) { SEL[2 * qi] = (unsigned)msk; SEL[2 * qi + 1] = (unsigned)(msk >> 32); lds_or(UNI, (unsigned)msk); lds_or(UNI + 1, (unsigned)(msk >> 32)); }
         }
         __syncthreads();
-        unsigned long long uni = ((unsigned long long)__builtin_amdgcn_readfirstlane((int)UNI[1]) << 32) | (unsigned)__builtin_amdgcn_readfirstlane((int)UNI[0]);
         {
-            const int tid = mk_ltid(), lane = tid & 63, r32 = lane & 31, hi = lane >> 5, qpos = q0 + r32; const LAS float* tb = TB + w * NSA_TBS; (void)lane; (void)hi; (void)tb; (void)qpos; (void)r32;
-            const unsigned mlo = SEL[2 * r32], mhi = SEL[2 * r32 + 1];
+            const int tid = mk_ltid(), lane = tid & 63, r32 = lane & 31, hi = lane >> 5, qpos = q0 + r32;
+            const unsigned long long uni = ((unsigned long long)(unsigned)__builtin_amdgcn_readfirstlane((int)UNI[1]) << 32) | (unsigned)__builtin_amdgcn_readfirstlane((int)UNI[0]);
             const bf16_t* Kg = QKV + (size_t)(b * SEQ) * EVEN_PAD + E_KS + g * 64; const bf16_t* Vg = QKV + (size_t)(b * SEQ) * EVEN_PAD + E_VS + g * 64;
 #pragma unroll
             for (int r = 0; r < 16; ++r) { oT[0][r] = 0.f; oT[1][r] = 0.f; }
             m = -INFINITY; l = 0.f;
-            int t = __builtin_ctzll(uni); uni &= uni - 1;
-            v4u kr = ld_tile(Kg, 64 * t, EVEN_PAD, tid), vr = ld_tile(Vg, 64 * t, EVEN_PAD, tid);
-            int it = 0;
-            for (;;) {
-                const int buf = it & 1; ++it;
-                st_tile(KT + buf * TILEB, kr, tid); st_tile(VT + buf * TILEB, vr, tid);
-                __syncthreads();
-                const int tn = uni ? __builtin_ctzll(uni) : -1; uni &= uni - 1;
-                if (tn >= 0) { kr = ld_tile(Kg, 64 * tn, EVEN_PAD, tid); vr = ld_tile(Vg, 64 * tn, EVEN_PAD, tid); }
-                const bool mine = ((t < 32 ? (mlo >> t) : (mhi >> (t - 32))) & 1u) != 0u;
-                v16f p0, p1;
-                qk_tile(KT + buf * TILEB, qf, p0, p1, r32, hi);
-#pragma unroll
-                for (int r = 0; r < 16; ++r) {
-                    const int d0 = qpos - (64 * t + crow(r, hi)), d1 = d0 - 32;
-                    const float s0 = p0[r] * C1 + tb[min(max(d0, 0), 1024)], s1 = p1[r] * C1 + tb[min(max(d1, 0), 1024)];
-                    p0[r] = (mine && d0 >= 0) ? s0 : -INFINITY; p1[r] = (mine && d1 >= 0) ? s1 : -INFINITY;
-                }
-                softmax_step(p0, p1, oT, m, l);
-                pv_tile(VT + buf * TILEB, p0, p1, oT, lane);
-                if (tn < 0) break;
-                t = tn;
-            }
+            NsaSelSc sc; sc.tb = TS + w * NSA_TS; sc.qpos = qpos; sc.hi = hi; sc.q0 = q0; sc.mlo = SEL[2 * r32]; sc.mhi = SEL[2 * r32 + 1];
+            attn_engine<false>(lds, Kg, Vg, EVEN_PAD, nullptr, MaskSeq{uni}, qf, oT, m, l, sc, tid, lane);
             l += __shfl_xor(l, 32);
-            const float sc = (l > 0.f) ? gt[1] / l : 0.f;
-#pragma unroll
-            for (int r = 0; r < 16; ++r) { ot[0][r] += sc * oT[0][r]; ot[1][r] += sc * oT[1][r]; }
+            const float scl = (l > 0.f) ? NSA_GATE(1) / l : 0.f;
+            ot[0] = ot[0] + oT[0] * scl; ot[1] = ot[1] + oT[1] * scl;
         }
         {
-            const int tid = mk_ltid(), lane = tid & 63, r32 = lane & 31, hi = lane >> 5, qpos = q0 + r32; const LAS float* tb = TB + w * NSA_TBS; (void)lane; (void)hi; (void)tb; (void)qpos; (void)r32;
+            const int tid = mk_ltid(), lane = tid & 63, r32 = lane & 31, hi = lane >> 5, qpos = q0 + r32;
             const bf16_t* Kg = QKV + (size_t)(b * SEQ) * EVEN_PAD + E_KW + g * 64; const bf16_t* Vg = QKV + (size_t)(b * SEQ) * EVEN_PAD + E_VW + g * 64;
 #pragma unroll
             for (int r = 0; r < 16; ++r) { oT[0][r] = 0.f; oT[1][r] = 0.f; }
             m = -INFINITY; l = 0.f;
-            const int t1 = (q0 + 31) >> 6, t0 = (q0 >= 511) ? ((q0 - 511) >> 6) : 0;
-            __syncthreads();
-            v4u kr = ld_tile(Kg, 64 * t0, EVEN_PAD, tid), vr = ld_tile(Vg, 64 * t0, EVEN_PAD, tid);
-            for (int t = t0; t <= t1; ++t) {
-                const int buf = t & 1;
-                st_tile(KT + buf * TILEB, kr, tid); st_tile(VT + buf * TILEB, vr, tid);
-                __syncthreads();
-                if (t + 1 <= t1) { kr = ld_tile(Kg, 64 * (t + 1), EVEN_PAD, tid); vr = ld_tile(Vg, 64 * (t + 1), EVEN_PAD, tid); }
-                v16f p0, p1;
-                qk_tile(KT + buf * TILEB, qf, p0, p1, r32, hi);
-#pragma unroll
-                for (int r = 0; r < 16; ++r) {
-                    const int d0 = qpos - (64 * t + crow(r, hi)), d1 = d0 - 32;
-                    const float s0 = p0[r] * C1 + tb[min(max(d0, 0), 1024)], s1 = p1[r] * C1 + tb[min(max(d1, 0), 1024)];
-                    p0[r] = (d0 >= 0 && d0 < 512) ? s0 : -INFINITY; p1[r] = (d1 >= 0 && d1 < 512) ? s1 : -INFINITY;
-                }
-                softmax_step(p0, p1, oT, m, l);
-                pv_tile(VT + buf * TILEB, p0, p1, oT, lane);
-            }
+            NsaWinSc sc; sc.tb = TW + w * NSA_TW; sc.qpos = qpos; sc.hi = hi;
+            attn_engine<false>(lds, Kg, Vg, EVEN_PAD, nullptr, RangeSeq{(q0 >= 511) ? ((q0 - 511) >> 6) : 0, (q0 + 31) >> 6}, qf, oT, m, l, sc, tid, lane);
             l += __shfl_xor(l, 32);
-            const float sc = (l > 0.f) ? gt[2] / l : 0.f;
-#pragma unroll
-            for (int r = 0; r < 16; ++r) { ot[0][r] += sc * oT[0][r]; ot[1][r] += sc * oT[1][r]; }
-        }
-        { const int tid = mk_ltid(), lane = tid & 63, r32 = lane & 31, hi = lane >> 5, qpos = q0 + r32; const LAS float* tb = TB + w * NSA_TBS; (void)lane; (void)hi; (void)tb; (void)qpos; (void)r32; store_o(AO + (size_t)(b * SEQ + qpos) * DM + 1024 + hq * 64, ot, hi); }
+            const float scl = (l > 0.f) ? NSA_GATE(2) / l : 0.f;
+            ot[0] = ot[0] + oT[0] * scl; ot[1] = ot[1] + oT[1] * scl;
+            store_o(AO + (size_t)(b * SEQ + qpos) * DM + 1024 + hq * 64, ot, hi);
+        }
     }
 }
 
```

After: 8.753 ms. -3.3%, faster.
